# Optimization experiments

Measured on AMD Instinct MI355X. Metric: run time of the kernel, lower is better.

## Reference

```python
"""One inference step of a hybrid flow-matching backbone: DEPTH layers with shared weights serving
(i) a context pass over x_prompt and (ii) a denoising step over x_sample.

Layer: adaLN-modulated RMSNorm -> four parallel head groups fed by ONE combined input projection
(differential attention | GQA with per-head qk-RMSNorm and 2-D axial rotary, swept in 128-query blocks |
bidirectional S5 complex-diagonal SSM + GLU | multi-head latent attention with decoupled rotary key),
concatenated into ONE output projection, gated residual -> adaLN-modulated RMSNorm -> squared-ReLU MLP,
gated residual. One final RMSNorm. Context tokens use c_ctx and read only context; latent tokens use c
and read context + latent (one softmax over both; SSM latent scans start from the context final states).

Inputs (cache / state layout, leading dim DEC_BATCH):
  x_prompt (BATCH, SEQ, D_MODEL), x_sample (DEC_BATCH, DEC_SEQ, D_MODEL)
  cache_diff_k   (DEC_BATCH, DEPTH, PAST_LEN, DIFF_HEADS, 2*DIFF_QK)
  cache_diff_v   (DEC_BATCH, DEPTH, PAST_LEN, DIFF_HEADS, DIFF_V)
  cache_gqa_k    (DEC_BATCH, DEPTH, PAST_LEN, GQA_KV_HEADS, GQA_HEAD_DIM)
  cache_gqa_v    (DEC_BATCH, DEPTH, PAST_LEN, GQA_KV_HEADS, GQA_HEAD_DIM)
  cache_mla_ckv  (DEC_BATCH, DEPTH, PAST_LEN, MLA_KV_RANK)
  cache_mla_krope(DEC_BATCH, DEPTH, PAST_LEN, MLA_ROPE)
  state_ssm_re / state_ssm_im (DEC_BATCH, DEPTH, 2, SSM_GROUPS, SSM_STATE)  [dir 0 fwd, 1 bwd]
  c (DEC_BATCH, D_MODEL), c_ctx (D_MODEL,), then weights stacked over DEPTH.
Output tuple:
  (y_prompt (BATCH, SEQ, D_MODEL), y_sample (DEC_BATCH, DEC_SEQ, D_MODEL),
   new_diff_k (BATCH, DEPTH, SEQ, DIFF_HEADS, 2*DIFF_QK), new_diff_v (BATCH, DEPTH, SEQ, DIFF_HEADS, DIFF_V),
   new_gqa_k (BATCH, DEPTH, SEQ, GQA_KV_HEADS, GQA_HEAD_DIM), new_gqa_v (same),
   new_mla_ckv (BATCH, DEPTH, SEQ, MLA_KV_RANK), new_mla_krope (BATCH, DEPTH, SEQ, MLA_ROPE),
   new_ssm_re (BATCH, DEPTH, 2, SSM_GROUPS, SSM_STATE), new_ssm_im (same))
"""
import math
import jax, jax.numpy as jnp
from jax import lax
import numpy as np

D_MODEL = 1024
BATCH = 32
SEQ = 256
DEPTH = 2
DEC_BATCH = 4
DEC_SEQ = 1024
PAST_LEN = 512

GRID_W = 64
QUERY_BLOCK = 128
ROPE_THETA = 10000.0
EPS = 1e-6
DIFF_HEADS = 4
DIFF_QK = 32
DIFF_V = 64
GQA_HEADS = 4
GQA_KV_HEADS = 2
GQA_HEAD_DIM = 64
SSM_WIDTH = 256
SSM_GROUP = 16
SSM_GROUPS = SSM_WIDTH // SSM_GROUP
SSM_STATE = 64
MLA_HEADS = 4
MLA_Q_RANK = 192
MLA_KV_RANK = 128
MLA_NOPE = 64
MLA_ROPE = 32
MLA_V = 64
MIX_WIDTH = DIFF_HEADS * DIFF_V + GQA_HEADS * GQA_HEAD_DIM + SSM_WIDTH + MLA_HEADS * MLA_V
IN_SIZES = (DIFF_HEADS * 2 * DIFF_QK, DIFF_HEADS * 2 * DIFF_QK, DIFF_HEADS * DIFF_V,
            GQA_HEADS * GQA_HEAD_DIM, GQA_KV_HEADS * GQA_HEAD_DIM, GQA_KV_HEADS * GQA_HEAD_DIM,
            SSM_WIDTH, MLA_Q_RANK, MLA_KV_RANK, MLA_ROPE)
IN_COLS = sum(IN_SIZES)
D_FF = 4 * D_MODEL
N_MOD = 6


F32 = jnp.float32


def rmsnorm(x, g):
    xf = x.astype(F32)
    y = xf * lax.rsqrt(jnp.mean(xf * xf, axis=-1, keepdims=True) + EPS)
    return (y * g.astype(F32)).astype(x.dtype)


def rope_angles(t, rot_dim):
    rows = t // GRID_W
    row = jnp.repeat(jnp.arange(rows), GRID_W).astype(F32)
    col = jnp.tile(jnp.arange(GRID_W), rows).astype(F32)
    n = rot_dim // 4
    freq = ROPE_THETA ** (-jnp.arange(n, dtype=F32) / n)
    return row[:, None] * freq, col[:, None] * freq


def apply_rope2d(x, ang_row, ang_col):
    shape = (x.shape[1],) + (1,) * (x.ndim - 3) + (ang_row.shape[-1],)
    half = x.shape[-1] // 2
    xf = x.astype(F32)

    def rot(part, ang):
        cos = jnp.cos(ang).reshape(shape)
        sin = jnp.sin(ang).reshape(shape)
        x1, x2 = jnp.split(part, 2, axis=-1)
        return jnp.concatenate([x1 * cos - x2 * sin, x1 * sin + x2 * cos], axis=-1)

    out = jnp.concatenate([rot(xf[..., :half], ang_row), rot(xf[..., half:], ang_col)], axis=-1)
    return out.astype(x.dtype)


def attend(q, k, v, scale):
    b, tq, hq, dk = q.shape
    hkv = k.shape[2]
    g = hq // hkv
    dv = v.shape[-1]
    qb = min(QUERY_BLOCK, tq)
    nb = tq // qb
    qs = (q.astype(F32) * scale).reshape(b, nb, qb, hkv, g, dk).transpose(1, 0, 2, 3, 4, 5)
    kf = k.astype(F32)
    vf = v.astype(F32)

    def block(qblk):
        s = jnp.einsum('bqhgd,bkhd->bhgqk', qblk, kf)
        p = jax.nn.softmax(s, axis=-1)
        return jnp.einsum('bhgqk,bkhd->bqhgd', p, vf)

    o = lax.map(block, qs)
    return o.transpose(1, 0, 2, 3, 4, 5).reshape(b, tq, hq, dv)


def diff_attention(q, k, v, p, lam_init):
    lam = (jnp.exp(jnp.sum(p['diff_lq1'].astype(F32) * p['diff_lk1'].astype(F32)))
           - jnp.exp(jnp.sum(p['diff_lq2'].astype(F32) * p['diff_lk2'].astype(F32))) + lam_init)
    scale = DIFF_QK ** -0.5
    o1 = attend(q[..., 0, :], k[..., 0, :], v, scale)
    o2 = attend(q[..., 1, :], k[..., 1, :], v, scale)
    o = rmsnorm(o1 - lam * o2, p['diff_subln_g']) * (1.0 - lam_init)
    return o.reshape(o.shape[0], o.shape[1], -1)


def mla_expand(ckv_n, k_rope, w_ukv):
    b, t, _ = ckv_n.shape
    kv = (ckv_n @ w_ukv).reshape(b, t, MLA_HEADS, MLA_NOPE + MLA_V)
    k_nope, v = kv[..., :MLA_NOPE], kv[..., MLA_NOPE:]
    k_r = jnp.broadcast_to(k_rope[:, :, None, :], (b, t, MLA_HEADS, MLA_ROPE)).astype(k_nope.dtype)
    return jnp.concatenate([k_nope, k_r], axis=-1), v


def _linrec(e1, e2):
    a1, b1 = e1
    a2, b2 = e2
    return a1 * a2, a2 * b1 + b2


def ssm_scan(u, a_re, a_im, log_dt, b_re, b_im, c_re, c_im, h0):
    lam = lax.complex(a_re.astype(F32), a_im.astype(F32))
    dt = jnp.exp(log_dt.astype(F32))[:, None]
    a_bar = jnp.exp(lam * dt)
    b_bar = ((a_bar - 1.0) / lam)[..., None] * lax.complex(b_re.astype(F32), b_im.astype(F32))
    c_mat = lax.complex(c_re.astype(F32), c_im.astype(F32))
    bu = jnp.einsum('gpc,btgc->btgp', b_bar, u.astype(jnp.complex64))
    bu = bu.at[:, 0].add(a_bar * h0)
    a_seq = jnp.broadcast_to(a_bar, bu.shape)
    _, h = lax.associative_scan(_linrec, (a_seq, bu), axis=1)
    y = jnp.einsum('gcp,btgp->btgc', c_mat, h).real
    return y, h[:, -1]


def ssm_mixer(u, h0_re, h0_im, p):
    b, t, _ = u.shape
    uf = u.astype(F32).reshape(b, t, SSM_GROUPS, SSM_GROUP)
    h0 = lax.complex(h0_re.astype(F32), h0_im.astype(F32))
    ys, finals = [], []
    for d in range(2):
        ud = uf if d == 0 else jnp.flip(uf, axis=1)
        y, h_last = ssm_scan(ud, p['ssm_a_re'][d], p['ssm_a_im'][d], p['ssm_log_dt'][d],
                             p['ssm_b_re'][d], p['ssm_b_im'][d], p['ssm_c_re'][d], p['ssm_c_im'][d],
                             h0[:, d])
        ys.append(y if d == 0 else jnp.flip(y, axis=1))
        finals.append(h_last)
    y = ys[0] + ys[1] + uf * p['ssm_d'].astype(F32).reshape(SSM_GROUPS, SSM_GROUP)
    g = jax.nn.gelu(y.reshape(b, t, SSM_WIDTH))
    z = g @ p['ssm_w_glu'].astype(F32)
    out = z[..., :SSM_WIDTH] * jax.nn.sigmoid(z[..., SSM_WIDTH:])
    h_fin = jnp.stack(finals, axis=1)
    return out, h_fin.real, h_fin.imag


def token_mixers(h, p, lam_init, ctx, angs):
    b, t, _ = h.shape
    idx = np.cumsum(IN_SIZES)[:-1].tolist()
    dq, dk, dv, gq, gk, gv, u, cq, ckv, kr = jnp.split(h @ p['w_in'], idx, axis=-1)
    dq = dq.reshape(b, t, DIFF_HEADS, 2, DIFF_QK)
    dk = dk.reshape(b, t, DIFF_HEADS, 2, DIFF_QK)
    dv = dv.reshape(b, t, DIFF_HEADS, DIFF_V)
    gq = rmsnorm(gq.reshape(b, t, GQA_HEADS, GQA_HEAD_DIM), p['gqa_qn_g'])
    gk = rmsnorm(gk.reshape(b, t, GQA_KV_HEADS, GQA_HEAD_DIM), p['gqa_kn_g'])
    gv = gv.reshape(b, t, GQA_KV_HEADS, GQA_HEAD_DIM)
    ckv_n = rmsnorm(ckv, p['mla_kvn_g'])
    mq = (rmsnorm(cq, p['mla_qn_g']) @ p['mla_w_uq']).reshape(b, t, MLA_HEADS, MLA_NOPE + MLA_ROPE)
    own = (dk.reshape(b, t, DIFF_HEADS, 2 * DIFF_QK), dv, gk, gv, ckv_n, kr)
    if angs is not None:
        a_diff, a_gqa, a_mla = angs
        dq = apply_rope2d(dq, *a_diff)
        dk = apply_rope2d(dk, *a_diff)
        gq = apply_rope2d(gq, *a_gqa)
        gk = apply_rope2d(gk, *a_gqa)
        mq = jnp.concatenate([mq[..., :MLA_NOPE], apply_rope2d(mq[..., MLA_NOPE:], *a_mla)], axis=-1)
        kr = apply_rope2d(kr, *a_mla)
    mk, mv = mla_expand(ckv_n, kr, p['mla_w_ukv'])
    if ctx is None:
        h0_re = jnp.zeros((b, 2, SSM_GROUPS, SSM_STATE), F32)
        h0_im = jnp.zeros((b, 2, SSM_GROUPS, SSM_STATE), F32)
    else:
        c_dk, c_dv, c_gk, c_gv, c_ckv, c_kr, h0_re, h0_im = ctx
        dk = jnp.concatenate([c_dk.reshape(b, -1, DIFF_HEADS, 2, DIFF_QK), dk], axis=1)
        dv = jnp.concatenate([c_dv, dv], axis=1)
        gk = jnp.concatenate([c_gk, gk], axis=1)
        gv = jnp.concatenate([c_gv, gv], axis=1)
        c_mk, c_mv = mla_expand(c_ckv, c_kr, p['mla_w_ukv'])
        mk = jnp.concatenate([c_mk, mk], axis=1)
        mv = jnp.concatenate([c_mv, mv], axis=1)
    o_diff = diff_attention(dq, dk, dv, p, lam_init)
    o_gqa = attend(gq, gk, gv, GQA_HEAD_DIM ** -0.5).reshape(b, t, -1)
    o_ssm, hT_re, hT_im = ssm_mixer(u, h0_re, h0_im, p)
    o_mla = attend(mq, mk, mv, (MLA_NOPE + MLA_ROPE) ** -0.5).reshape(b, t, -1)
    mixed = jnp.concatenate([o_diff, o_gqa, o_ssm, o_mla], axis=-1).astype(h.dtype)
    return mixed @ p['w_out'], own + (hT_re, hT_im)


def sq_relu_mlp(h, p):
    a = jax.nn.relu(h @ p['mlp_w1'])
    return (a * a) @ p['mlp_w2']


def adaln(cond, p):
    return jax.nn.silu(cond.astype(F32)) @ p['w_ada'] + p['b_ada']


def layer(x, mod, p, lam_init, ctx, angs):
    sh1, sc1, g1, sh2, sc2, g2 = jnp.split(mod.astype(x.dtype), N_MOD, axis=-1)
    h = rmsnorm(x, p['norm1_g']) * (1.0 + sc1) + sh1
    mix, st = token_mixers(h, p, lam_init, ctx, angs)
    x = x + g1 * mix
    h = rmsnorm(x, p['norm2_g']) * (1.0 + sc2) + sh2
    x = x + g2 * sq_relu_mlp(h, p)
    return x, st


def setup_inputs(seed: int = 0) -> dict:
    key = jax.random.key(seed)
    ks = iter(jax.random.split(key, 64))
    L, G, P, C = DEPTH, SSM_GROUPS, SSM_STATE, SSM_GROUP

    def nrm(shape, scale=1.0):
        return jax.random.normal(next(ks), shape, F32) * scale

    def gain(shape):
        return 1.0 + nrm(shape, 0.02)

    return {
        'x_prompt': nrm((BATCH, SEQ, D_MODEL)),
        'x_sample': nrm((DEC_BATCH, DEC_SEQ, D_MODEL)),
        'cache_diff_k': nrm((DEC_BATCH, L, PAST_LEN, DIFF_HEADS, 2 * DIFF_QK)),
        'cache_diff_v': nrm((DEC_BATCH, L, PAST_LEN, DIFF_HEADS, DIFF_V)),
        'cache_gqa_k': nrm((DEC_BATCH, L, PAST_LEN, GQA_KV_HEADS, GQA_HEAD_DIM)),
        'cache_gqa_v': nrm((DEC_BATCH, L, PAST_LEN, GQA_KV_HEADS, GQA_HEAD_DIM)),
        'cache_mla_ckv': nrm((DEC_BATCH, L, PAST_LEN, MLA_KV_RANK)),
        'cache_mla_krope': nrm((DEC_BATCH, L, PAST_LEN, MLA_ROPE)),
        'state_ssm_re': nrm((DEC_BATCH, L, 2, G, P), 0.3),
        'state_ssm_im': nrm((DEC_BATCH, L, 2, G, P), 0.3),
        'c': nrm((DEC_BATCH, D_MODEL)),
        'c_ctx': nrm((D_MODEL,)),
        'norm1_g': gain((L, D_MODEL)),
        'norm2_g': gain((L, D_MODEL)),
        'w_ada': nrm((L, D_MODEL, N_MOD * D_MODEL), 0.5 * D_MODEL ** -0.5),
        'b_ada': nrm((L, N_MOD * D_MODEL), 0.02),
        'w_in': nrm((L, D_MODEL, IN_COLS), D_MODEL ** -0.5),
        'w_out': nrm((L, MIX_WIDTH, D_MODEL), MIX_WIDTH ** -0.5),
        'diff_lq1': nrm((L, DIFF_QK), 0.1),
        'diff_lk1': nrm((L, DIFF_QK), 0.1),
        'diff_lq2': nrm((L, DIFF_QK), 0.1),
        'diff_lk2': nrm((L, DIFF_QK), 0.1),
        'diff_subln_g': gain((L, DIFF_V)),
        'gqa_qn_g': gain((L, GQA_HEAD_DIM)),
        'gqa_kn_g': gain((L, GQA_HEAD_DIM)),
        'ssm_a_re': -0.5 + nrm((L, 2, G, P), 0.01),
        'ssm_a_im': math.pi * jnp.arange(P, dtype=F32) + nrm((L, 2, G, P), 0.01),
        'ssm_log_dt': jax.random.uniform(next(ks), (L, 2, G), F32, math.log(1e-3), math.log(1e-1)),
        'ssm_b_re': nrm((L, 2, G, P, C), (2 * C) ** -0.5),
        'ssm_b_im': nrm((L, 2, G, P, C), (2 * C) ** -0.5),
        'ssm_c_re': nrm((L, 2, G, C, P), (2 * P) ** -0.5),
        'ssm_c_im': nrm((L, 2, G, C, P), (2 * P) ** -0.5),
        'ssm_d': nrm((L, SSM_WIDTH)),
        'ssm_w_glu': nrm((L, SSM_WIDTH, 2 * SSM_WIDTH), SSM_WIDTH ** -0.5),
        'mla_qn_g': gain((L, MLA_Q_RANK)),
        'mla_kvn_g': gain((L, MLA_KV_RANK)),
        'mla_w_uq': nrm((L, MLA_Q_RANK, MLA_HEADS * (MLA_NOPE + MLA_ROPE)), MLA_Q_RANK ** -0.5),
        'mla_w_ukv': nrm((L, MLA_KV_RANK, MLA_HEADS * (MLA_NOPE + MLA_V)), MLA_KV_RANK ** -0.5),
        'mlp_w1': nrm((L, D_MODEL, D_FF), D_MODEL ** -0.5),
        'mlp_w2': nrm((L, D_FF, D_MODEL), D_FF ** -0.5),
        'final_norm_g': gain((D_MODEL,)),
    }


def reference(x_prompt, x_sample, cache_diff_k, cache_diff_v, cache_gqa_k, cache_gqa_v, cache_mla_ckv,
              cache_mla_krope, state_ssm_re, state_ssm_im, c, c_ctx, norm1_g, norm2_g, w_ada, b_ada, w_in,
              w_out, diff_lq1, diff_lk1, diff_lq2, diff_lk2, diff_subln_g, gqa_qn_g, gqa_kn_g, ssm_a_re,
              ssm_a_im, ssm_log_dt, ssm_b_re, ssm_b_im, ssm_c_re, ssm_c_im, ssm_d, ssm_w_glu, mla_qn_g,
              mla_kvn_g, mla_w_uq, mla_w_ukv, mlp_w1, mlp_w2, final_norm_g):
    layers = [dict(norm1_g=norm1_g[l], norm2_g=norm2_g[l], w_ada=w_ada[l], b_ada=b_ada[l], w_in=w_in[l],
                   w_out=w_out[l], diff_lq1=diff_lq1[l], diff_lk1=diff_lk1[l], diff_lq2=diff_lq2[l],
                   diff_lk2=diff_lk2[l], diff_subln_g=diff_subln_g[l], gqa_qn_g=gqa_qn_g[l],
                   gqa_kn_g=gqa_kn_g[l], ssm_a_re=ssm_a_re[l], ssm_a_im=ssm_a_im[l],
                   ssm_log_dt=ssm_log_dt[l], ssm_b_re=ssm_b_re[l], ssm_b_im=ssm_b_im[l],
                   ssm_c_re=ssm_c_re[l], ssm_c_im=ssm_c_im[l], ssm_d=ssm_d[l], ssm_w_glu=ssm_w_glu[l],
                   mla_qn_g=mla_qn_g[l], mla_kvn_g=mla_kvn_g[l], mla_w_uq=mla_w_uq[l],
                   mla_w_ukv=mla_w_ukv[l], mlp_w1=mlp_w1[l], mlp_w2=mlp_w2[l])
              for l in range(DEPTH)]
    lam_inits = [0.8 - 0.6 * math.exp(-0.3 * l) for l in range(DEPTH)]

    x = x_prompt
    ctx_states = []
    for l in range(DEPTH):
        p = layers[l]
        x, st = layer(x, adaln(c_ctx, p)[None, None], p, lam_inits[l], None, None)
        ctx_states.append(st)
    y_prompt = rmsnorm(x, final_norm_g)

    t_lat = x_sample.shape[1]
    angs = (rope_angles(t_lat, DIFF_QK), rope_angles(t_lat, GQA_HEAD_DIM), rope_angles(t_lat, MLA_ROPE))
    x = x_sample
    for l in range(DEPTH):
        p = layers[l]
        ctx = (cache_diff_k[:, l], cache_diff_v[:, l], cache_gqa_k[:, l], cache_gqa_v[:, l],
               cache_mla_ckv[:, l], cache_mla_krope[:, l], state_ssm_re[:, l], state_ssm_im[:, l])
        x, _ = layer(x, adaln(c, p)[:, None], p, lam_inits[l], ctx, angs)
    y_sample = rmsnorm(x, final_norm_g)

    new_diff_k = jnp.stack([s[0] for s in ctx_states], axis=1)
    new_diff_v = jnp.stack([s[1] for s in ctx_states], axis=1)
    new_gqa_k = jnp.stack([s[2] for s in ctx_states], axis=1)
    new_gqa_v = jnp.stack([s[3] for s in ctx_states], axis=1)
    new_mla_ckv = jnp.stack([s[4] for s in ctx_states], axis=1)
    new_mla_krope = jnp.stack([s[5] for s in ctx_states], axis=1)
    new_ssm_re = jnp.stack([s[6] for s in ctx_states], axis=1)
    new_ssm_im = jnp.stack([s[7] for s in ctx_states], axis=1)
    return (y_prompt, y_sample, new_diff_k, new_diff_v, new_gqa_k, new_gqa_v, new_mla_ckv, new_mla_krope,
            new_ssm_re, new_ssm_im)
```

## Files before the change

### kernel.hip

```cpp
#include <hip/hip_runtime.h>
#include <hip/hip_cooperative_groups.h>
#include <cstdio>
namespace cg = cooperative_groups;

#ifndef MEGA
#define MEGA 1
#endif

#define DI __device__ __forceinline__
typedef unsigned short u16;
typedef __attribute__((ext_vector_type(8))) short bf16x8;
typedef __attribute__((ext_vector_type(4))) short bf16x4;
typedef __attribute__((ext_vector_type(2))) __bf16 bf2_t;
typedef __attribute__((ext_vector_type(2))) float f32x2;
typedef __attribute__((ext_vector_type(4))) float f32x4;
typedef __attribute__((ext_vector_type(16))) float f32x16;
typedef __attribute__((ext_vector_type(4))) unsigned u32x4;
typedef __attribute__((ext_vector_type(2))) unsigned u32x2;

#define MFMA32(a, b, c) __builtin_amdgcn_mfma_f32_32x32x16_bf16((a), (b), (c), 0, 0, 0)
#define MFMA16(a, b, c) __builtin_amdgcn_mfma_f32_16x16x32_bf16((a), (b), (c), 0, 0, 0)

constexpr int NT = 12288;
constexpr int NCTX = 8192;
constexpr int NKR = 14336;
constexpr int NP = 1920;
constexpr float EPSF = 1e-6f;
constexpr float LOG2E = 1.4426950408889634f;

enum { I_XP = 0, I_XS, I_CDK, I_CDV, I_CGK, I_CGV, I_CCKV, I_CKR, I_SRE, I_SIM, I_C, I_CCTX, I_N1G, I_N2G, I_WADA, I_BADA,
       I_WIN, I_WOUT, I_LQ1, I_LK1, I_LQ2, I_LK2, I_SUBLN, I_QNG, I_KNG, I_ARE, I_AIM, I_LOGDT, I_BRE, I_BIM, I_CRE, I_CIM,
       I_SSMD, I_WGLU, I_MQNG, I_MKVNG, I_WUQ, I_WUKV, I_W1, I_W2, I_FNG, N_IN };

constexpr size_t O_Y = 0;
constexpr size_t O_DK = 12582912;
constexpr size_t O_DV = 16777216;
constexpr size_t O_GK = 20971520;
constexpr size_t O_GV = 23068672;
constexpr size_t O_CKV = 25165824;
constexpr size_t O_KR = 27262976;
constexpr size_t O_SRE = 27787264;
constexpr size_t O_SIM = 27918336;

constexpr size_t al256(size_t x) { return (x + 255) & ~(size_t)255; }
constexpr size_t OFF_MOD = 0;
constexpr size_t OFF_CTR = al256(OFF_MOD + 2 * 5 * 6144 * 4);
constexpr size_t OFF_BAR = al256(OFF_CTR + 256);
constexpr size_t OFF_ROPE = al256(OFF_BAR + 3456 * 4);
constexpr size_t OFF_ABAR = al256(OFF_ROPE + 2 * 64 * 16 * 8);
constexpr size_t OFF_ATAB = al256(OFF_ABAR + 64 * 64 * 8);
constexpr size_t OFF_CTAB = al256(OFF_ATAB + 64 * 128 * 16 * 2);
constexpr size_t OFF_WIN = al256(OFF_CTAB + 64 * 16 * 128 * 2);
constexpr size_t OFF_WOUT = al256(OFF_WIN + (size_t)2 * 1920 * 1024 * 2);
constexpr size_t OFF_W1 = al256(OFF_WOUT + (size_t)2 * 1024 * 1024 * 2);
constexpr size_t OFF_W2 = al256(OFF_W1 + (size_t)2 * 4096 * 1024 * 2);
constexpr size_t OFF_WUQ = al256(OFF_W2 + (size_t)2 * 4096 * 1024 * 2);
constexpr size_t OFF_WUKV = al256(OFF_WUQ + (size_t)2 * 384 * 192 * 2);
constexpr size_t OFF_WGLU = al256(OFF_WUKV + (size_t)2 * 512 * 128 * 2);
constexpr size_t OFF_H = al256(OFF_WGLU + (size_t)2 * 512 * 256 * 2);
constexpr size_t OFF_MIXED = OFF_H;
constexpr size_t OFF_BIG = al256(OFF_H + (size_t)NT * 1024 * 2);
constexpr size_t OFF_PROJ = OFF_BIG;
constexpr size_t OFF_DQ = al256(OFF_PROJ + (size_t)NT * NP * 4);
constexpr size_t OFF_DKB = al256(OFF_DQ + (size_t)NT * 256 * 2);
constexpr size_t OFF_DVT = al256(OFF_DKB + (size_t)NKR * 256 * 2);
constexpr size_t OFF_GQ = al256(OFF_DVT + (size_t)NKR * 256 * 2);
constexpr size_t OFF_GKB = al256(OFF_GQ + (size_t)NT * 256 * 2);
constexpr size_t OFF_GVT = al256(OFF_GKB + (size_t)NKR * 128 * 2);
constexpr size_t OFF_MQ = al256(OFF_GVT + (size_t)NKR * 128 * 2);
constexpr size_t OFF_MKB = al256(OFF_MQ + (size_t)NT * 384 * 2);
constexpr size_t OFF_MVT = al256(OFF_MKB + (size_t)NKR * 384 * 2);
constexpr size_t OFF_CQN = al256(OFF_MVT + (size_t)NKR * 256 * 2);
constexpr size_t OFF_CKVN = al256(OFF_CQN + (size_t)NT * 192 * 2);
constexpr size_t OFF_YBUF = al256(OFF_CKVN + (size_t)NKR * 128 * 2);
constexpr size_t OFF_END1 = al256(OFF_YBUF + (size_t)2 * NT * 256 * 4);
constexpr size_t OFF_A = OFF_BIG;
constexpr size_t OFF_END2 = al256(OFF_A + (size_t)NT * 4096 * 2);
constexpr size_t WS_NEED = OFF_END1 > OFF_END2 ? OFF_END1 : OFF_END2;
static_assert(WS_NEED <= (size_t)256 * 1024 * 1024, "workspace over 256 MiB");

constexpr int LDS_BYTES = 2 * 2 * 128 * 72 * 2;

struct P {
  const float* in[N_IN];
  float* out;
  char* ws;
};

DI unsigned pack2(float a, float b) { f32x2 v = {a, b}; return __builtin_bit_cast(unsigned, __builtin_convertvector(v, bf2_t)); }
DI u16 f2bf(float a) { return (u16)(pack2(a, 0.f) & 0xffffu); }
DI bf16x8 pack8(f32x4 a, f32x4 b) {
  u32x4 r = {pack2(a[0], a[1]), pack2(a[2], a[3]), pack2(b[0], b[1]), pack2(b[2], b[3])};
  return __builtin_bit_cast(bf16x8, r);
}
DI u32x2 pack4(f32x4 a) { u32x2 r = {pack2(a[0], a[1]), pack2(a[2], a[3])}; return r; }
DI int get_tid() { int t = threadIdx.x; asm volatile("" : "+v"(t)); return t; }
DI float fexp2(float x) { return __builtin_amdgcn_exp2f(x); }
DI float frcp(float x) { return __builtin_amdgcn_rcpf(x); }
DI float fsigmoid(float w) { return frcp(1.f + fexp2(-w * LOG2E)); }
DI float gelu_tanh(float x) { return x * fsigmoid(1.5957691216057308f * (x + 0.044715f * x * x * x)); }
DI float wave_sum(float v) {
#pragma unroll
  for (int o = 32; o >= 1; o >>= 1) v += __shfl_xor(v, o);
  return v;
}
DI void wave_lds_fence() {
  asm volatile("s_waitcnt lgkmcnt(0)" ::: "memory");
  __builtin_amdgcn_wave_barrier();
}
DI int fetch_item(int* ctr, int lane) {
  int v = 0;
  if (lane == 0) v = atomicAdd(ctr, 1);
  return __builtin_amdgcn_readfirstlane(v);
}
DI size_t vt_off(int b_all, int head, int H) {
  if (b_all < 32) return ((size_t)(b_all * H + head) * 64) * 256;
  return (size_t)32 * H * 64 * 256 + ((size_t)((b_all - 32) * H + head) * 64) * 1536;
}
DI int mod_index(int row) { return row < NCTX ? 0 : 1 + ((row - NCTX) >> 10); }

DI void transpose_tile(const float* __restrict__ src, u16* __restrict__ dst, int K, int N, int k0, int n0, bool glu, float* t) {
  const int tid = get_tid();
  const int tx = tid & 15, ty = tid >> 4;
#pragma unroll
  for (int i = 0; i < 4; ++i) {
    int kk = ty + 16 * i;
    int n = n0 + 4 * tx;
    f32x4 v = {0.f, 0.f, 0.f, 0.f};
    if (n < N) v = *(const f32x4*)(src + (size_t)(k0 + kk) * N + n);
    t[kk * 65 + 4 * tx + 0] = v[0];
    t[kk * 65 + 4 * tx + 1] = v[1];
    t[kk * 65 + 4 * tx + 2] = v[2];
    t[kk * 65 + 4 * tx + 3] = v[3];
  }
  __syncthreads();
#pragma unroll
  for (int i = 0; i < 2; ++i) {
    int c = tid + 256 * i;
    int nn = c >> 3, kc = (c & 7) * 8;
    f32x4 a, b;
#pragma unroll
    for (int e = 0; e < 4; ++e) { a[e] = t[(kc + e) * 65 + nn]; b[e] = t[(kc + 4 + e) * 65 + nn]; }
    int n = n0 + nn;
    int drow = n;
    if (glu) { drow = (n < 256) ? ((n >> 5) * 64 + (n & 31)) : (((n - 256) >> 5) * 64 + 32 + (n & 31)); }
    *(bf16x8*)(dst + (size_t)drow * K + k0 + kc) = pack8(a, b);
  }
  __syncthreads();
}

DI void prologue(const P& p, char* smem) {
  const int tid = get_tid();
  float* fs = (float*)smem;
  constexpr int N_ADA = 384, N_TAB = 64, N_MISC = 1, N_TR = 5700;
  constexpr int TOTAL = N_ADA + N_TAB + N_MISC;
  for (int it = blockIdx.x; it < TOTAL; it += gridDim.x) {
    if (it < N_ADA) {
      const int l = it / 192, ch = it % 192;
      float* sc = fs;
      float* red = fs + 5 * 1024;
      for (int i = tid; i < 5 * 1024; i += 256) {
        int m = i >> 10, k = i & 1023;
        float c = (m == 0) ? p.in[I_CCTX][k] : p.in[I_C][(m - 1) * 1024 + k];
        sc[i] = c * fsigmoid(c);
      }
      __syncthreads();
      const int col = tid & 31, kg = tid >> 5;
      const float* w = p.in[I_WADA] + ((size_t)l * 1024 + kg * 128) * 6144 + ch * 32 + col;
      float a0 = 0, a1 = 0, a2 = 0, a3 = 0, a4 = 0;
#pragma unroll 16
      for (int k = 0; k < 128; ++k) {
        float wv = w[(size_t)k * 6144];
        int kk = kg * 128 + k;
        a0 += sc[kk] * wv; a1 += sc[1024 + kk] * wv; a2 += sc[2048 + kk] * wv; a3 += sc[3072 + kk] * wv; a4 += sc[4096 + kk] * wv;
      }
      red[(kg * 5 + 0) * 32 + col] = a0; red[(kg * 5 + 1) * 32 + col] = a1; red[(kg * 5 + 2) * 32 + col] = a2;
      red[(kg * 5 + 3) * 32 + col] = a3; red[(kg * 5 + 4) * 32 + col] = a4;
      __syncthreads();
      if (tid < 160) {
        int m = tid >> 5, c2 = tid & 31;
        float s = 0;
#pragma unroll
        for (int g = 0; g < 8; ++g) s += red[(g * 5 + m) * 32 + c2];
        int n = ch * 32 + c2;
        s += p.in[I_BADA][l * 6144 + n];
        ((float*)(p.ws + OFF_MOD))[((size_t)l * 5 + m) * 6144 + n] = s;
      }
      __syncthreads();
    } else if (it < N_ADA + N_TAB) {
      const int idx = it - N_ADA;
      if (tid < 64) {
        const int pp = tid;
        float are = p.in[I_ARE][idx * 64 + pp], aim = p.in[I_AIM][idx * 64 + pp];
        float dt = expf(p.in[I_LOGDT][idx]);
        float zr = are * dt, zi = aim * dt;
        float e = expf(zr);
        float abr = e * cosf(zi), abi = e * sinf(zi);
        float d2 = are * are + aim * aim;
        float nr = abr - 1.f, ni = abi;
        float qr = (nr * are + ni * aim) / d2, qi = (ni * are - nr * aim) / d2;
        u16* at = (u16*)(p.ws + OFF_ATAB) + (size_t)idx * 128 * 16;
        u16* ct = (u16*)(p.ws + OFF_CTAB) + (size_t)idx * 16 * 128;
        for (int c = 0; c < 16; ++c) {
          float bre = p.in[I_BRE][((size_t)idx * 64 + pp) * 16 + c], bim = p.in[I_BIM][((size_t)idx * 64 + pp) * 16 + c];
          at[(2 * pp) * 16 + c] = f2bf(qr * bre - qi * bim);
          at[(2 * pp + 1) * 16 + c] = f2bf(qr * bim + qi * bre);
          float cre = p.in[I_CRE][((size_t)idx * 16 + c) * 64 + pp], cim = p.in[I_CIM][((size_t)idx * 16 + c) * 64 + pp];
          ct[c * 128 + 2 * pp] = f2bf(cre);
          ct[c * 128 + 2 * pp + 1] = f2bf(-cim);
        }
        float* ab = (float*)(p.ws + OFF_ABAR) + ((size_t)idx * 64 + pp) * 2;
        ab[0] = abr; ab[1] = abi;
      }
    } else if (it < N_ADA + N_TAB + N_MISC) {
      f32x2* tab = (f32x2*)(p.ws + OFF_ROPE);
      for (int i = tid; i < 2 * 64 * 16; i += 256) {
        int kind = i >> 10, pos = (i >> 4) & 63, fi = i & 15;
        int n = kind ? 16 : 8;
        float freq = expf(-(float)(fi % n) / (float)n * 9.210340371976184f);
        float ang = (float)pos * freq;
        f32x2 cs = {cosf(ang), sinf(ang)};
        tab[i] = cs;
      }
      if (tid < 64) ((int*)(p.ws + OFF_CTR))[tid] = 0;
    }
  }
  struct TrD { const float* src; u16* dst; int K, N, k0, n0; bool glu; };
  auto decode = [&](int tt) {
    TrD d; d.glu = false;
    const int l = tt / 2850;
    int r = tt % 2850; int kt, nt;
    if (r < 480) { d.src = p.in[I_WIN] + (size_t)l * 1024 * 1888; d.dst = (u16*)(p.ws + OFF_WIN) + (size_t)l * 1920 * 1024; d.K = 1024; d.N = 1888; kt = r / 30; nt = r % 30; }
    else if (r < 736) { r -= 480; d.src = p.in[I_WOUT] + (size_t)l * 1024 * 1024; d.dst = (u16*)(p.ws + OFF_WOUT) + (size_t)l * 1024 * 1024; d.K = 1024; d.N = 1024; kt = r / 16; nt = r % 16; }
    else if (r < 1760) { r -= 736; d.src = p.in[I_W1] + (size_t)l * 1024 * 4096; d.dst = (u16*)(p.ws + OFF_W1) + (size_t)l * 4096 * 1024; d.K = 1024; d.N = 4096; kt = r / 64; nt = r % 64; }
    else if (r < 2784) { r -= 1760; d.src = p.in[I_W2] + (size_t)l * 4096 * 1024; d.dst = (u16*)(p.ws + OFF_W2) + (size_t)l * 1024 * 4096; d.K = 4096; d.N = 1024; kt = r / 16; nt = r % 16; }
    else if (r < 2802) { r -= 2784; d.src = p.in[I_WUQ] + (size_t)l * 192 * 384; d.dst = (u16*)(p.ws + OFF_WUQ) + (size_t)l * 384 * 192; d.K = 192; d.N = 384; kt = r / 6; nt = r % 6; }
    else if (r < 2818) { r -= 2802; d.src = p.in[I_WUKV] + (size_t)l * 128 * 512; d.dst = (u16*)(p.ws + OFF_WUKV) + (size_t)l * 512 * 128; d.K = 128; d.N = 512; kt = r / 8; nt = r % 8; }
    else { r -= 2818; d.src = p.in[I_WGLU] + (size_t)l * 256 * 512; d.dst = (u16*)(p.ws + OFF_WGLU) + (size_t)l * 512 * 256; d.K = 256; d.N = 512; kt = r / 8; nt = r % 8; d.glu = true; }
    d.k0 = kt * 64; d.n0 = nt * 64;
    return d;
  };
  const int tx = tid & 15, ty = tid >> 4;
  auto tload = [&](const TrD& d, f32x4 (&v)[4]) {
#pragma unroll
    for (int i = 0; i < 4; ++i) {
      const int kk = ty + 16 * i, n = d.n0 + 4 * tx;
      f32x4 z = {0.f, 0.f, 0.f, 0.f};
      v[i] = (n < d.N) ? *(const f32x4*)(d.src + (size_t)(d.k0 + kk) * d.N + n) : z;
    }
  };
  const int tb = (int)gridDim.x - 1 - (int)blockIdx.x;
  if (tb < N_TR) {
    TrD cur = decode(tb);
    f32x4 cv[4];
    tload(cur, cv);
    for (int tt = tb; tt < N_TR; tt += gridDim.x) {
      const bool more = tt + (int)gridDim.x < N_TR;
      TrD nxt = decode(more ? tt + (int)gridDim.x : tt);
      f32x4 nv[4];
      if (more) tload(nxt, nv);
#pragma unroll
      for (int i = 0; i < 4; ++i) {
        const int kk = ty + 16 * i;
        fs[kk * 65 + 4 * tx + 0] = cv[i][0]; fs[kk * 65 + 4 * tx + 1] = cv[i][1]; fs[kk * 65 + 4 * tx + 2] = cv[i][2]; fs[kk * 65 + 4 * tx + 3] = cv[i][3];
      }
      __syncthreads();
#pragma unroll
      for (int i = 0; i < 2; ++i) {
        const int c = tid + 256 * i, nn = c >> 3, kc = (c & 7) * 8;
        f32x4 a, b;
#pragma unroll
        for (int e = 0; e < 4; ++e) { a[e] = fs[(kc + e) * 65 + nn]; b[e] = fs[(kc + 4 + e) * 65 + nn]; }
        const int n = cur.n0 + nn;
        int drow = n;
        if (cur.glu) drow = (n < 256) ? ((n >> 5) * 64 + (n & 31)) : (((n - 256) >> 5) * 64 + 32 + (n & 31));
        *(bf16x8*)(cur.dst + (size_t)drow * cur.K + cur.k0 + kc) = pack8(a, b);
      }
      __syncthreads();
      cur = nxt;
      if (more) {
#pragma unroll
        for (int i = 0; i < 4; ++i) cv[i] = nv[i];
      }
    }
  }
}

DI const float* x_row_src(const P& p, int layer, int row) {
  if (layer == 0) return row < NCTX ? p.in[I_XP] + (size_t)row * 1024 : p.in[I_XS] + (size_t)(row - NCTX) * 1024;
  return p.out + (size_t)row * 1024;
}
DI void norm_phase(const P& p, int layer, int which) {
  const int tid_ = get_tid();
  const int lane = tid_ & 63;
  const int gw = blockIdx.x * 4 + (tid_ >> 6), nw = gridDim.x * 4;
  auto src_of = [&](int row) { return (which == 0) ? x_row_src(p, layer, row) : (const float*)(p.out + (size_t)row * 1024); };
  f32x4 v[4];
  if (gw < NT) {
    const float* xs = src_of(gw);
#pragma unroll
    for (int i = 0; i < 4; ++i) v[i] = *(const f32x4*)(xs + (i * 64 + lane) * 4);
  }
  for (int row = gw; row < NT; row += nw) {
    f32x4 nv[4];
    const bool more = row + nw < NT;
    if (more) {
      const float* xs = src_of(row + nw);
#pragma unroll
      for (int i = 0; i < 4; ++i) nv[i] = *(const f32x4*)(xs + (i * 64 + lane) * 4);
    }
    float ss = 0;
#pragma unroll
    for (int i = 0; i < 4; ++i) ss += v[i][0] * v[i][0] + v[i][1] * v[i][1] + v[i][2] * v[i][2] + v[i][3] * v[i][3];
    ss = wave_sum(ss);
    const float r = rsqrtf(ss * (1.f / 1024.f) + EPSF);
    if (which == 2) {
      f32x4 g[4];
#pragma unroll
      for (int i = 0; i < 4; ++i) g[i] = *(const f32x4*)(p.in[I_FNG] + (i * 64 + lane) * 4);
#pragma unroll
      for (int i = 0; i < 4; ++i) {
        int e = (i * 64 + lane) * 4;
        f32x4 o = v[i] * r * g[i];
        *(f32x4*)(p.out + (size_t)row * 1024 + e) = o;
      }
    } else {
      const float* gn = p.in[which == 0 ? I_N1G : I_N2G] + layer * 1024;
      const float* md = (const float*)(p.ws + OFF_MOD) + ((size_t)layer * 5 + mod_index(row)) * 6144 + (which == 0 ? 0 : 3072);
      u16* h = (u16*)(p.ws + OFF_H) + (size_t)row * 1024;
      f32x4 g[4], sh[4], sc[4];
#pragma unroll
      for (int i = 0; i < 4; ++i) {
        int e = (i * 64 + lane) * 4;
        g[i] = *(const f32x4*)(gn + e);
        sh[i] = *(const f32x4*)(md + e);
        sc[i] = *(const f32x4*)(md + 1024 + e);
      }
      if (which == 0 && layer == 0) {
#pragma unroll
        for (int i = 0; i < 4; ++i) *(f32x4*)(p.out + (size_t)row * 1024 + (i * 64 + lane) * 4) = v[i];
      }
#pragma unroll
      for (int i = 0; i < 4; ++i) {
        int e = (i * 64 + lane) * 4;
        f32x4 o = v[i] * r * g[i] * (1.f + sc[i]) + sh[i];
        *(u32x2*)(h + e) = pack4(o);
      }
    }
    if (more) {
#pragma unroll
      for (int i = 0; i < 4; ++i) v[i] = nv[i];
    }
  }
}

template <int AMODE>
DI u32x4 load_a(const P& p, int layer, const u16* A, int lda, int row, int k) {
  if (AMODE == 0) {
    return *(const u32x4*)(A + (size_t)row * lda + k);
  } else {
    const float* y0 = (const float*)(p.ws + OFF_YBUF) + (size_t)row * 256 + k;
    const float* y1 = y0 + (size_t)NT * 256;
    const float* u = (const float*)(p.ws + OFF_PROJ) + (size_t)row * NP + 1280 + k;
    const float* d = p.in[I_SSMD] + layer * 256 + k;
    f32x4 r0, r1;
#pragma unroll
    for (int hh = 0; hh < 2; ++hh) {
      f32x4 a = *(const f32x4*)(y0 + 4 * hh), b = *(const f32x4*)(y1 + 4 * hh), c = *(const f32x4*)(u + 4 * hh), dd = *(const f32x4*)(d + 4 * hh);
      f32x4 s = a + b + c * dd;
      f32x4 g = {gelu_tanh(s[0]), gelu_tanh(s[1]), gelu_tanh(s[2]), gelu_tanh(s[3])};
      if (hh == 0) r0 = g; else r1 = g;
    }
    return __builtin_bit_cast(u32x4, pack8(r0, r1));
  }
}

template <int AMODE>
DI void gemm_core(const P& p, int layer, const u16* __restrict__ A, int lda, const u16* __restrict__ Bt, int K, int m0, int n0, char* smem,
                  f32x16 (&acc)[2][2]) {
  const int tid = get_tid(), lane = tid & 63, wave = tid >> 6, wm = wave >> 1, wn = wave & 1, l32 = lane & 31, hh = lane >> 5;
  u16* As = (u16*)smem;
  u16* Bs = As + 2 * 128 * 72;
#pragma unroll
  for (int bi = 0; bi < 2; ++bi)
#pragma unroll
    for (int bj = 0; bj < 2; ++bj)
#pragma unroll
      for (int r = 0; r < 16; ++r) acc[bi][bj][r] = 0.f;
  u32x4 ra[4], rb[4];
  const int nk = K / 64;
#pragma unroll
  for (int i = 0; i < 4; ++i) {
    int c = tid + 256 * i, r = c >> 3, kc = (c & 7) * 8;
    ra[i] = load_a<AMODE>(p, layer, A, lda, m0 + r, kc);
    rb[i] = *(const u32x4*)(Bt + (size_t)(n0 + r) * K + kc);
  }
#pragma unroll
  for (int i = 0; i < 4; ++i) {
    int c = tid + 256 * i, r = c >> 3, kc = (c & 7) * 8;
    *(u32x4*)(As + r * 72 + kc) = ra[i];
    *(u32x4*)(Bs + r * 72 + kc) = rb[i];
  }
  __syncthreads();
  for (int kt = 0; kt < nk; ++kt) {
    const int buf = kt & 1;
    const bool more = (kt + 1 < nk);
    if (more) {
      const int k0 = (kt + 1) * 64;
#pragma unroll
      for (int i = 0; i < 4; ++i) {
        int c = tid + 256 * i, r = c >> 3, kc = (c & 7) * 8;
        ra[i] = load_a<AMODE>(p, layer, A, lda, m0 + r, k0 + kc);
        rb[i] = *(const u32x4*)(Bt + (size_t)(n0 + r) * K + k0 + kc);
      }
    }
    const u16* as = As + buf * 128 * 72 + (wm * 64 + l32) * 72 + hh * 8;
    const u16* bs = Bs + buf * 128 * 72 + (wn * 64 + l32) * 72 + hh * 8;
#pragma unroll
    for (int ks = 0; ks < 4; ++ks) {
      bf16x8 a0 = *(const bf16x8*)(as + ks * 16);
      bf16x8 a1 = *(const bf16x8*)(as + 32 * 72 + ks * 16);
      bf16x8 b0 = *(const bf16x8*)(bs + ks * 16);
      bf16x8 b1 = *(const bf16x8*)(bs + 32 * 72 + ks * 16);
      acc[0][0] = MFMA32(a0, b0, acc[0][0]);
      acc[0][1] = MFMA32(a0, b1, acc[0][1]);
      acc[1][0] = MFMA32(a1, b0, acc[1][0]);
      acc[1][1] = MFMA32(a1, b1, acc[1][1]);
    }
    if (more) {
      const int nb = buf ^ 1;
#pragma unroll
      for (int i = 0; i < 4; ++i) {
        int c = tid + 256 * i, r = c >> 3, kc = (c & 7) * 8;
        *(u32x4*)(As + nb * 128 * 72 + r * 72 + kc) = ra[i];
        *(u32x4*)(Bs + nb * 128 * 72 + r * 72 + kc) = rb[i];
      }
    }
    __syncthreads();
  }
}

#define LAS3 __attribute__((address_space(3)))
DI void stage_tile_dma(const u16* __restrict__ G, int ld, int row0, int k0, char* lds, int tid) {
#pragma unroll
  for (int i = 0; i < 4; ++i) {
    const int q = tid + 256 * i, r = q >> 3, c = (q & 7) ^ ((r >> 1) & 7);
    __builtin_amdgcn_global_load_lds((const unsigned*)(G + (size_t)(row0 + r) * ld + k0 + c * 8), (LAS3 unsigned*)(lds + q * 16), 16, 0, 0);
  }
}

struct TD { const u16* A; const u16* B; int lda, ldb, k0, nk, m0, n0; };
DI void stage_td(const TD& d, int kt, char* stage_base, int tid) {
  stage_tile_dma(d.A, d.lda, d.m0, d.k0 + kt * 64, stage_base, tid);
  stage_tile_dma(d.B, d.ldb, d.n0, d.k0 + kt * 64, stage_base + 16384, tid);
}
DI void gemm_stream(const TD& cur, bool has_next, const TD& nxt, char* smem, int& buf, f32x16 (&acc)[2][2]) {
  const int tid = get_tid(), lane = tid & 63, wave = tid >> 6, wm = wave >> 1, wn = wave & 1, l32 = lane & 31, hh = lane >> 5;
#pragma unroll
  for (int bi = 0; bi < 2; ++bi)
#pragma unroll
    for (int bj = 0; bj < 2; ++bj)
#pragma unroll
      for (int r = 0; r < 16; ++r) acc[bi][bj][r] = 0.f;
  const int swz = (l32 >> 1) & 7;
  const int arow = (wm * 64 + l32) * 128, brow = (wn * 64 + l32) * 128;
  const int c0 = ((0 + hh) ^ swz) * 16, c1 = ((2 + hh) ^ swz) * 16, c2 = ((4 + hh) ^ swz) * 16, c3 = ((6 + hh) ^ swz) * 16;
  asm volatile("s_waitcnt vmcnt(0)" ::: "memory");
  __syncthreads();
  const int nk = cur.nk;
  for (int kt = 0; kt < nk; ++kt) {
    if (kt + 1 < nk) stage_td(cur, kt + 1, smem + (buf ^ 1) * 32768, tid);
    else if (has_next) stage_td(nxt, 0, smem + (buf ^ 1) * 32768, tid);
    const char* as = smem + buf * 32768 + arow;
    const char* bs = smem + buf * 32768 + 16384 + brow;
    bf16x8 fa0[2], fa1[2], fb0[2], fb1[2];
    fa0[0] = *(const bf16x8*)(as + c0); fa1[0] = *(const bf16x8*)(as + 4096 + c0);
    fb0[0] = *(const bf16x8*)(bs + c0); fb1[0] = *(const bf16x8*)(bs + 4096 + c0);
#pragma unroll
    for (int ks = 0; ks < 4; ++ks) {
      const int cb = ks & 1, nb = cb ^ 1;
      if (ks < 3) {
        const int co = (ks == 0) ? c1 : (ks == 1) ? c2 : c3;
        fa0[nb] = *(const bf16x8*)(as + co); fa1[nb] = *(const bf16x8*)(as + 4096 + co);
        fb0[nb] = *(const bf16x8*)(bs + co); fb1[nb] = *(const bf16x8*)(bs + 4096 + co);
      }
      __builtin_amdgcn_s_setprio(1);
      acc[0][0] = MFMA32(fa0[cb], fb0[cb], acc[0][0]);
      acc[0][1] = MFMA32(fa0[cb], fb1[cb], acc[0][1]);
      acc[1][0] = MFMA32(fa1[cb], fb0[cb], acc[1][0]);
      acc[1][1] = MFMA32(fa1[cb], fb1[cb], acc[1][1]);
      __builtin_amdgcn_s_setprio(0);
    }
    buf ^= 1;
    if (kt + 1 < nk) {
      asm volatile("s_waitcnt vmcnt(0)" ::: "memory");
      __syncthreads();
    }
  }
}

#define EPI_IDX                                                                                        \
  const int tid = get_tid(), lane = tid & 63, wave = tid >> 6, wm = wave >> 1, wn = wave & 1, l32 = lane & 31, hh = lane >> 5; \
  (void)tid; (void)lane; (void)wave; (void)wm; (void)wn; (void)l32; (void)hh;
DI int crow(int r, int hh) { return (r & 3) + 8 * (r >> 2) + 4 * hh; }

DI void phase_g1(const P& p, int layer, char* smem) {
  EPI_IDX
  const u16* A = (const u16*)(p.ws + OFF_H);
  const u16* Bt = (const u16*)(p.ws + OFF_WIN) + (size_t)layer * 1920 * 1024;
  float* proj = (float*)(p.ws + OFF_PROJ);
  constexpr int MT = NT / 128, NTL = NP / 128;
  const int xcd_ = blockIdx.x & 7, xj_ = blockIdx.x >> 3, xn_ = gridDim.x >> 3;
  constexpr int MPX = MT / 8;
  auto tile_at = [&](int u) { TD d; d.A = A; d.B = Bt; d.lda = 1024; d.ldb = 1024; d.k0 = 0; d.nk = 16; d.m0 = (xcd_ * MPX + u % MPX) * 128; d.n0 = (u / MPX) * 128; return d; };
  int buf = 0;
  TD cur = tile_at(xj_ < MPX * NTL ? xj_ : 0);
  if (xj_ < MPX * NTL) stage_td(cur, 0, smem, tid);
  for (int u = xj_; u < MPX * NTL; u += xn_) {
    const bool has_next = (u + xn_ < MPX * NTL);
    const TD nxt = tile_at(has_next ? u + xn_ : u);
    const int m0 = cur.m0, n0 = cur.n0;
    f32x16 acc[2][2];
    gemm_stream(cur, has_next, nxt, smem, buf, acc);
    cur = nxt;
    const bool lat = m0 >= NCTX;
    const int b_all = lat ? 32 + ((m0 - NCTX) >> 10) : (m0 >> 8);
    const int nkk = lat ? 1536 : 256;
#pragma unroll
    for (int bi = 0; bi < 2; ++bi)
#pragma unroll
      for (int bj = 0; bj < 2; ++bj) {
        const int rb = m0 + wm * 64 + bi * 32;
        const int cb = n0 + wn * 64 + bj * 32;
        const int col = cb + l32;
#pragma unroll
        for (int r = 0; r < 16; ++r) proj[(size_t)(rb + crow(r, hh)) * NP + col] = acc[bi][bj][r];
        const bool isdv = (cb >= 512 && cb < 768), isgv = (cb >= 1152 && cb < 1280);
        if (isdv || isgv) {
          u16* vt; int f;
          if (isdv) { f = col - 512; vt = (u16*)(p.ws + OFF_DVT) + vt_off(b_all, f >> 6, 4); }
          else { f = col - 1152; vt = (u16*)(p.ws + OFF_GVT) + vt_off(b_all, f >> 6, 2); }
          vt += (size_t)(f & 63) * nkk;
#pragma unroll
          for (int j = 0; j < 4; ++j) {
            int row = rb + 16 * (j >> 1) + 8 * hh + 4 * (j & 1);
            int key = lat ? 512 + ((row - NCTX) & 1023) : (row & 255);
            f32x4 v = {acc[bi][bj][4 * j], acc[bi][bj][4 * j + 1], acc[bi][bj][4 * j + 2], acc[bi][bj][4 * j + 3]};
            *(u32x2*)(vt + key) = pack4(v);
          }
        }
      }
  }
}

DI void phase_g2(const P& p, int layer, char* smem) {
  EPI_IDX
  constexpr int T_MQ = (NT / 128) * 3, T_MKV = (NKR / 128) * 4, T_GLU = (NT / 128) * 4;
  const f32x2* tab32 = (const f32x2*)(p.ws + OFF_ROPE);
  auto tile_at = [&](int t) {
    TD d; d.k0 = 0;
    if (t < T_MQ) { d.A = (const u16*)(p.ws + OFF_CQN); d.B = (const u16*)(p.ws + OFF_WUQ) + (size_t)layer * 384 * 192; d.lda = 192; d.ldb = 192; d.nk = 3; d.m0 = (t / 3) * 128; d.n0 = (t % 3) * 128; }
    else { const int t2 = t - T_MQ; d.A = (const u16*)(p.ws + OFF_CKVN); d.B = (const u16*)(p.ws + OFF_WUKV) + (size_t)layer * 512 * 128; d.lda = 128; d.ldb = 128; d.nk = 2; d.m0 = (t2 / 4) * 128; d.n0 = (t2 % 4) * 128; }
    return d;
  };
  int buf = 0;
  const int t_first = blockIdx.x;
  TD cur = tile_at(t_first < T_MQ + T_MKV ? t_first : 0);
  if (t_first < T_MQ + T_MKV) stage_td(cur, 0, smem, tid);
  for (int t = blockIdx.x; t < T_MQ + T_MKV; t += gridDim.x) {
    const bool has_next = (t + (int)gridDim.x < T_MQ + T_MKV);
    const TD nxt = tile_at(has_next ? t + (int)gridDim.x : t);
    f32x16 acc[2][2];
    const int m0 = cur.m0, n0 = cur.n0;
    gemm_stream(cur, has_next, nxt, smem, buf, acc);
    cur = nxt;
    if (t < T_MQ) {
      const bool lat = m0 >= NCTX;
      const float scl = 0.10206207261596575f * LOG2E;
      u16* mq = (u16*)(p.ws + OFF_MQ);
#pragma unroll
      for (int bi = 0; bi < 2; ++bi)
#pragma unroll
        for (int bj = 0; bj < 2; ++bj) {
          const int rb = m0 + wm * 64 + bi * 32;
          const int cb = n0 + wn * 64 + bj * 32;
          const int col = cb + l32;
          const bool isrope = lat && ((cb % 96) == 64);
          const int e = l32, w2 = e & 15, fi = w2 & 7;
          const bool isx2 = w2 >= 8, half = e >= 16;
          f32x2 csv[16];
#pragma unroll
          for (int r = 0; r < 16; ++r) {
            const int row = rb + crow(r, hh);
            int tt = (row - NCTX) & 1023;
            int pos = half ? (tt & 63) : (tt >> 6);
            f32x2 one = {1.f, 0.f};
            csv[r] = isrope ? tab32[pos * 16 + fi] : one;
          }
#pragma unroll
          for (int r = 0; r < 16; ++r) {
            float v = acc[bi][bj][r];
            const int row = rb + crow(r, hh);
            if (isrope) {
              float pv = __shfl_xor(v, 8);
              v = v * csv[r][0] + (isx2 ? pv : -pv) * csv[r][1];
            }
            mq[(size_t)row * 384 + col] = f2bf(v * scl);
          }
        }
    } else {
      const int nt = n0 >> 7;
      const bool lat = m0 >= NCTX;
      const int b_all = lat ? 32 + (m0 - NCTX) / 1536 : (m0 >> 8);
      const int nkk = lat ? 1536 : 256;
      const int kbase = lat ? (m0 - NCTX) % 1536 : (m0 & 255);
      const int head = nt;
      u16* mk = (u16*)(p.ws + OFF_MKB);
      u16* mvt = (u16*)(p.ws + OFF_MVT) + vt_off(b_all, head, 4);
#pragma unroll
      for (int bi = 0; bi < 2; ++bi)
#pragma unroll
        for (int bj = 0; bj < 2; ++bj) {
          const int rloc = wm * 64 + bi * 32;
          const int wcol = wn * 64 + bj * 32 + l32;
          if (wn == 0) {
#pragma unroll
            for (int r = 0; r < 16; ++r) mk[(size_t)(m0 + rloc + crow(r, hh)) * 384 + head * 96 + wcol] = f2bf(acc[bi][bj][r]);
          } else {
            u16* vt = mvt + (size_t)(wcol - 64) * nkk + kbase + rloc;
#pragma unroll
            for (int j = 0; j < 4; ++j) {
              f32x4 v = {acc[bi][bj][4 * j], acc[bi][bj][4 * j + 1], acc[bi][bj][4 * j + 2], acc[bi][bj][4 * j + 3]};
              *(u32x2*)(vt + 16 * (j >> 1) + 8 * hh + 4 * (j & 1)) = pack4(v);
            }
          }
        }
    }
  }
  __syncthreads();
  for (int t2 = (int)gridDim.x - 1 - (int)blockIdx.x; t2 < T_GLU; t2 += gridDim.x) {
    {
      f32x16 acc[2][2];
      const int mt = t2 / 4, nt = t2 % 4, m0 = mt * 128, n0 = nt * 128;
      gemm_core<1>(p, layer, nullptr, 0, (const u16*)(p.ws + OFF_WGLU) + (size_t)layer * 512 * 256, 256, m0, n0, smem, acc);
      u16* mixed = (u16*)(p.ws + OFF_MIXED);
      const int q = (n0 + wn * 64) >> 6;
#pragma unroll
      for (int bi = 0; bi < 2; ++bi) {
        const int rb = m0 + wm * 64 + bi * 32;
#pragma unroll
        for (int r = 0; r < 16; ++r) {
          float z = acc[bi][0][r], g = acc[bi][1][r];
          mixed[(size_t)(rb + crow(r, hh)) * 1024 + 512 + q * 32 + l32] = f2bf(z * fsigmoid(g));
        }
      }
    }
  }
}

DI void phase_resid(const P& p, int layer, char* smem, bool is_out) {
  EPI_IDX
  const u16* A = is_out ? (const u16*)(p.ws + OFF_MIXED) : (const u16*)(p.ws + OFF_A);
  const int K = is_out ? 1024 : 4096;
  const u16* Bt = is_out ? (const u16*)(p.ws + OFF_WOUT) + (size_t)layer * 1024 * 1024 : (const u16*)(p.ws + OFF_W2) + (size_t)layer * 1024 * 4096;
  constexpr int MT = NT / 128, NTL = 8, MPX = MT / 8, NU = MPX * NTL;
  const int xcd_ = blockIdx.x & 7, xj_ = blockIdx.x >> 3, xn_ = gridDim.x >> 3;
  auto tile_at = [&](int u) {
    TD d; d.A = A; d.B = Bt; d.lda = K; d.ldb = K; d.nk = K / 64; d.k0 = 0;
    const int v = u;
    d.n0 = (is_out ? v / MPX : v % NTL) * 128;
    d.m0 = (xcd_ * MPX + (is_out ? v % MPX : v / NTL)) * 128;
    return d;
  };
  int buf = 0;
  TD cur = tile_at(xj_ < NU ? xj_ : 0);
  if (xj_ < NU) stage_td(cur, 0, smem, tid);
  for (int u = xj_; u < NU; u += xn_) {
    const bool has_next = (u + xn_ < NU);
    const TD nxt = tile_at(has_next ? u + xn_ : u);
    const int m0 = cur.m0, n0 = cur.n0;
    f32x16 acc[2][2];
    gemm_stream(cur, has_next, nxt, smem, buf, acc);
    cur = nxt;
    const float* gate = (const float*)(p.ws + OFF_MOD) + ((size_t)layer * 5 + mod_index(m0)) * 6144 + (is_out ? 2048 : 5120);
#pragma unroll
    for (int bi = 0; bi < 2; ++bi)
#pragma unroll
      for (int bj = 0; bj < 2; ++bj) {
        const int rb = m0 + wm * 64 + bi * 32;
        const int col = n0 + wn * 64 + bj * 32 + l32;
        const float g = gate[col];
        float rv[16];
#pragma unroll
        for (int r = 0; r < 16; ++r) rv[r] = p.out[(size_t)(rb + crow(r, hh)) * 1024 + col];
#pragma unroll
        for (int r = 0; r < 16; ++r) p.out[(size_t)(rb + crow(r, hh)) * 1024 + col] = rv[r] + g * acc[bi][bj][r];
      }
  }
}

DI void phase_g5(const P& p, int layer, char* smem) {
  EPI_IDX
  const u16* A = (const u16*)(p.ws + OFF_H);
  const u16* Bt = (const u16*)(p.ws + OFF_W1) + (size_t)layer * 4096 * 1024;
  u16* a = (u16*)(p.ws + OFF_A);
  constexpr int MT = NT / 128, NTL = 32;
  const int xcd_ = blockIdx.x & 7, xj_ = blockIdx.x >> 3, xn_ = gridDim.x >> 3;
  constexpr int MPX = MT / 8;
  auto tile_at = [&](int u) { TD d; d.A = A; d.B = Bt; d.lda = 1024; d.ldb = 1024; d.k0 = 0; d.nk = 16; d.m0 = (xcd_ * MPX + u % MPX) * 128; d.n0 = (u / MPX) * 128; return d; };
  int buf = 0;
  TD cur = tile_at(xj_ < MPX * NTL ? xj_ : 0);
  if (xj_ < MPX * NTL) stage_td(cur, 0, smem, tid);
  for (int u = xj_; u < MPX * NTL; u += xn_) {
    const bool has_next = (u + xn_ < MPX * NTL);
    const TD nxt = tile_at(has_next ? u + xn_ : u);
    const int m0 = cur.m0, n0 = cur.n0;
    f32x16 acc[2][2];
    gemm_stream(cur, has_next, nxt, smem, buf, acc);
    cur = nxt;
#pragma unroll
    for (int bi = 0; bi < 2; ++bi)
#pragma unroll
      for (int bj = 0; bj < 2; ++bj) {
        const int rb = m0 + wm * 64 + bi * 32;
        const int col = n0 + wn * 64 + bj * 32 + l32;
#pragma unroll
        for (int r = 0; r < 16; ++r) {
          float v = fmaxf(acc[bi][bj][r], 0.f);
          a[(size_t)(rb + crow(r, hh)) * 4096 + col] = f2bf(v * v);
        }
      }
  }
}

template <int R>
DI f32x4 rope4(f32x4 v, int lane, int t, const f32x2* tab) {
  constexpr int n = R / 4;
  const int e = (lane * 4) % R;
  const int half = e / (R / 2), w = e % (R / 2);
  const bool isx2 = w >= n;
  const int fi = w % n;
  const int pos = half ? (t & 63) : (t >> 6);
  f32x4 o;
#pragma unroll
  for (int i = 0; i < 4; ++i) {
    float pv = __shfl_xor(v[i], n / 4);
    f32x2 cs = tab[pos * 16 + fi + i];
    o[i] = v[i] * cs[0] + (isx2 ? pv : -pv) * cs[1];
  }
  return o;
}

DI void ssm_item(const P& p, int layer, int item, float* lds, int lane) {
  int b_all, r;
  if (item < 128) { b_all = 32 + item / 32; r = item % 32; } else { int it = item - 128; b_all = it / 32; r = it % 32; }
  const int dir = r >> 4, g = r & 15;
  const bool lat = b_all >= 32;
  const int T = lat ? 1024 : 256;
  const int row0 = lat ? NCTX + (b_all - 32) * 1024 : b_all * 256;
  const int tabidx = (layer * 2 + dir) * 16 + g;
  const int l32 = lane & 31, hh = lane >> 5, l16 = lane & 15, q4 = lane >> 4;
  const u16* atab = (const u16*)(p.ws + OFF_ATAB) + (size_t)tabidx * 128 * 16;
  const u16* ctab = (const u16*)(p.ws + OFF_CTAB) + (size_t)tabidx * 16 * 128;
  bf16x8 af[4], cf[4];
#pragma unroll
  for (int blk = 0; blk < 4; ++blk) af[blk] = *(const bf16x8*)(atab + (blk * 32 + l32) * 16 + hh * 8);
#pragma unroll
  for (int kk = 0; kk < 4; ++kk) cf[kk] = *(const bf16x8*)(ctab + l16 * 128 + kk * 32 + q4 * 8);
  const float* ab = (const float*)(p.ws + OFF_ABAR) + ((size_t)tabidx * 64 + lane) * 2;
  const float ar = ab[0], ai = ab[1];
  float hr = 0.f, hi = 0.f;
  if (lat) {
    size_t idx = ((size_t)((b_all - 32) * 2 + layer) * 2 + dir) * 1024 + g * 64 + lane;
    hr = p.in[I_SRE][idx]; hi = p.in[I_SIM][idx];
  }
  const float* proj = (const float*)(p.ws + OFF_PROJ);
  float* ybuf = (float*)(p.ws + OFF_YBUF) + (size_t)dir * NT * 256;
  f32x16 zero16;
#pragma unroll
  for (int i = 0; i < 16; ++i) zero16[i] = 0.f;
  f32x4 u0, u1;
  {
    const int t = dir ? (T - 1 - l32) : l32;
    const float* up = proj + (size_t)(row0 + t) * NP + 1280 + g * 16 + hh * 8;
    u0 = *(const f32x4*)up; u1 = *(const f32x4*)(up + 4);
  }
  for (int ch = 0; ch < T / 32; ++ch) {
    {
      bf16x8 uf = pack8(u0, u1);
      if (ch + 1 < T / 32) {
        const int n = (ch + 1) * 32 + l32;
        const int t = dir ? (T - 1 - n) : n;
        const float* up = proj + (size_t)(row0 + t) * NP + 1280 + g * 16 + hh * 8;
        u0 = *(const f32x4*)up; u1 = *(const f32x4*)(up + 4);
      }
#pragma unroll
      for (int blk = 0; blk < 4; ++blk) {
        f32x16 d = MFMA32(af[blk], uf, zero16);
#pragma unroll
        for (int j = 0; j < 4; ++j) {
          f32x4 v = {d[4 * j], d[4 * j + 1], d[4 * j + 2], d[4 * j + 3]};
          *(f32x4*)(lds + l32 * 132 + blk * 32 + 8 * j + 4 * hh) = v;
        }
      }
    }
    wave_lds_fence();
#pragma unroll
    for (int s = 0; s < 32; ++s) {
      f32x2 bu = *(const f32x2*)(lds + s * 132 + 2 * lane);
      float nr = ar * hr - ai * hi + bu[0];
      float ni = ar * hi + ai * hr + bu[1];
      hr = nr; hi = ni;
      f32x2 hv = {hr, hi};
      *(f32x2*)(lds + s * 132 + 2 * lane) = hv;
    }
    wave_lds_fence();
#pragma unroll
    for (int tb = 0; tb < 2; ++tb) {
      f32x4 y = {0.f, 0.f, 0.f, 0.f};
#pragma unroll
      for (int kk = 0; kk < 4; ++kk) {
        const float* hp = lds + (tb * 16 + l16) * 132 + kk * 32 + q4 * 8;
        f32x4 a0 = *(const f32x4*)hp, a1 = *(const f32x4*)(hp + 4);
        y = MFMA16(cf[kk], pack8(a0, a1), y);
      }
      const int n2 = ch * 32 + tb * 16 + l16;
      const int t2 = dir ? (T - 1 - n2) : n2;
      *(f32x4*)(ybuf + (size_t)(row0 + t2) * 256 + g * 16 + q4 * 4) = y;
    }
    wave_lds_fence();
  }
  if (!lat) {
    size_t idx = ((size_t)(b_all * 2 + layer) * 2 + dir) * 1024 + g * 64 + lane;
    p.out[O_SRE + idx] = hr;
    p.out[O_SIM + idx] = hi;
  }
}

DI void pp_row(const P& p, int layer, int row, int lane) {
  const float* pr = (const float*)(p.ws + OFF_PROJ) + (size_t)row * NP;
  const bool lat = row >= NCTX;
  int b, t, keyrow;
  if (!lat) { b = row >> 8; t = row & 255; keyrow = row; }
  else { int rr = row - NCTX; b = rr >> 10; t = rr & 1023; keyrow = NCTX + b * 1536 + 512 + t; }
  const f32x2* tab32 = (const f32x2*)(p.ws + OFF_ROPE);
  const f32x2* tab64 = tab32 + 64 * 16;
  const size_t orow = (size_t)(b * 2 + layer) * 256 + t;
  const f32x4 z4 = {0.f, 0.f, 0.f, 0.f};
  f32x4 v_dq = *(const f32x4*)(pr + lane * 4);
  f32x4 v_dk = *(const f32x4*)(pr + 256 + lane * 4);
  f32x4 v_dv = *(const f32x4*)(pr + 512 + lane * 4);
  f32x4 v_gq = *(const f32x4*)(pr + 768 + lane * 4);
  f32x4 v_gk = lane < 32 ? *(const f32x4*)(pr + 1024 + lane * 4) : z4;
  f32x4 v_gv = lane < 32 ? *(const f32x4*)(pr + 1152 + lane * 4) : z4;
  f32x4 v_cq = lane < 48 ? *(const f32x4*)(pr + 1536 + lane * 4) : z4;
  f32x4 v_ckv = lane < 32 ? *(const f32x4*)(pr + 1728 + lane * 4) : z4;
  f32x4 v_kr = lane < 8 ? *(const f32x4*)(pr + 1856 + lane * 4) : z4;
  const f32x4 g_q = *(const f32x4*)(p.in[I_QNG] + layer * 64 + (lane & 15) * 4);
  const f32x4 g_k = *(const f32x4*)(p.in[I_KNG] + layer * 64 + (lane & 15) * 4);
  const f32x4 g_cq = lane < 48 ? *(const f32x4*)(p.in[I_MQNG] + layer * 192 + lane * 4) : z4;
  const f32x4 g_ckv = lane < 32 ? *(const f32x4*)(p.in[I_MKVNG] + layer * 128 + lane * 4) : z4;
  f32x2 cs32[4], cs64[4];
  {
    const int e32 = (lane * 4) & 31, w32 = e32 & 15, p32 = (e32 >> 4) ? (t & 63) : (t >> 6), f32i = w32 & 7;
    const int e64 = (lane * 4) & 63, w64 = e64 & 31, p64 = (e64 >> 5) ? (t & 63) : (t >> 6), f64i = w64 & 15;
    const f32x2 one = {1.f, 0.f};
#pragma unroll
    for (int i = 0; i < 4; ++i) {
      cs32[i] = lat ? tab32[p32 * 16 + f32i + i] : one;
      cs64[i] = lat ? tab64[p64 * 16 + f64i + i] : one;
    }
  }
  const bool x2_32 = ((lane * 4) & 15) >= 8, x2_64 = ((lane * 4) & 31) >= 16;
  auto rope32 = [&](f32x4 v) {
    f32x4 o;
#pragma unroll
    for (int i = 0; i < 4; ++i) { float pv = __shfl_xor(v[i], 2); o[i] = v[i] * cs32[i][0] + (x2_32 ? pv : -pv) * cs32[i][1]; }
    return o;
  };
  auto rope64 = [&](f32x4 v) {
    f32x4 o;
#pragma unroll
    for (int i = 0; i < 4; ++i) { float pv = __shfl_xor(v[i], 4); o[i] = v[i] * cs64[i][0] + (x2_64 ? pv : -pv) * cs64[i][1]; }
    return o;
  };
  if (!lat) {
    *(f32x4*)(p.out + O_DK + orow * 256 + lane * 4) = v_dk;
    *(f32x4*)(p.out + O_DV + orow * 256 + lane * 4) = v_dv;
    if (lane < 32) *(f32x4*)(p.out + O_GV + orow * 128 + lane * 4) = v_gv;
    if (lane < 8) *(f32x4*)(p.out + O_KR + orow * 32 + lane * 4) = v_kr;
  }
  {
    f32x4 v = v_dq;
    if (lat) v = rope32(v);
    v = v * (0.17677669529663687f * LOG2E);
    *(u32x2*)((u16*)(p.ws + OFF_DQ) + (size_t)row * 256 + lane * 4) = pack4(v);
  }
  {
    f32x4 v = v_dk;
    if (lat) v = rope32(v);
    *(u32x2*)((u16*)(p.ws + OFF_DKB) + (size_t)keyrow * 256 + lane * 4) = pack4(v);
  }
  {
    f32x4 v = v_gq;
    float ss = v[0] * v[0] + v[1] * v[1] + v[2] * v[2] + v[3] * v[3];
    ss += __shfl_xor(ss, 1); ss += __shfl_xor(ss, 2); ss += __shfl_xor(ss, 4); ss += __shfl_xor(ss, 8);
    float r = rsqrtf(ss * (1.f / 64.f) + EPSF);
    v = v * r * g_q;
    if (lat) v = rope64(v);
    v = v * (0.125f * LOG2E);
    *(u32x2*)((u16*)(p.ws + OFF_GQ) + (size_t)row * 256 + lane * 4) = pack4(v);
  }
  {
    f32x4 v = v_gk;
    float ss = v[0] * v[0] + v[1] * v[1] + v[2] * v[2] + v[3] * v[3];
    ss += __shfl_xor(ss, 1); ss += __shfl_xor(ss, 2); ss += __shfl_xor(ss, 4); ss += __shfl_xor(ss, 8);
    float r = rsqrtf(ss * (1.f / 64.f) + EPSF);
    v = v * r * g_k;
    if (!lat) { if (lane < 32) *(f32x4*)(p.out + O_GK + orow * 128 + lane * 4) = v; }
    else v = rope64(v);
    if (lane < 32) *(u32x2*)((u16*)(p.ws + OFF_GKB) + (size_t)keyrow * 128 + lane * 4) = pack4(v);
  }
  {
    f32x4 v = v_cq;
    float ss = wave_sum(v[0] * v[0] + v[1] * v[1] + v[2] * v[2] + v[3] * v[3]);
    float r = rsqrtf(ss * (1.f / 192.f) + EPSF);
    v = v * r * g_cq;
    if (lane < 48) *(u32x2*)((u16*)(p.ws + OFF_CQN) + (size_t)row * 192 + lane * 4) = pack4(v);
  }
  {
    f32x4 v = v_ckv;
    float ss = wave_sum(v[0] * v[0] + v[1] * v[1] + v[2] * v[2] + v[3] * v[3]);
    float r = rsqrtf(ss * (1.f / 128.f) + EPSF);
    v = v * r * g_ckv;
    if (lane < 32) {
      if (!lat) *(f32x4*)(p.out + O_CKV + orow * 128 + lane * 4) = v;
      *(u32x2*)((u16*)(p.ws + OFF_CKVN) + (size_t)keyrow * 128 + lane * 4) = pack4(v);
    }
  }
  {
    f32x4 v = v_kr;
    if (lat) v = rope32(v);
    if (lane < 8) {
      u32x2 pk = pack4(v);
      u16* mk = (u16*)(p.ws + OFF_MKB) + (size_t)keyrow * 384 + 64 + lane * 4;
#pragma unroll
      for (int hd = 0; hd < 4; ++hd) *(u32x2*)(mk + hd * 96) = pk;
    }
  }
}

DI void pp_cached(const P& p, int layer, int crow_, int lane) {
  const int b = crow_ >> 9, j = crow_ & 511;
  const int keyrow = NCTX + b * 1536 + j;
  const size_t src = (size_t)(b * 2 + layer) * 512 + j;
  const int jp = (j & ~15) | (((j >> 2) & 1) << 3) | (((j >> 3) & 1) << 2) | (j & 3);
  const f32x4 z4 = {0.f, 0.f, 0.f, 0.f};
  const int l31 = lane & 31, l7 = lane & 7;
  f32x4 v_dk = *(const f32x4*)(p.in[I_CDK] + src * 256 + lane * 4);
  f32x4 v_dv = *(const f32x4*)(p.in[I_CDV] + src * 256 + lane * 4);
  f32x4 v_gk = *(const f32x4*)(p.in[I_CGK] + src * 128 + l31 * 4);
  f32x4 v_gv = *(const f32x4*)(p.in[I_CGV] + src * 128 + l31 * 4);
  f32x4 v_ckv = *(const f32x4*)(p.in[I_CCKV] + src * 128 + l31 * 4);
  f32x4 v_kr = *(const f32x4*)(p.in[I_CKR] + src * 32 + l7 * 4);
  (void)z4;
  *(u32x2*)((u16*)(p.ws + OFF_DKB) + (size_t)keyrow * 256 + lane * 4) = pack4(v_dk);
  {
    u16* vt = (u16*)(p.ws + OFF_DVT) + vt_off(32 + b, lane >> 4, 4) + (size_t)((lane & 15) * 4) * 1536 + jp;
#pragma unroll
    for (int i = 0; i < 4; ++i) vt[(size_t)i * 1536] = f2bf(v_dv[i]);
  }
  if (lane < 32) {
    *(u32x2*)((u16*)(p.ws + OFF_GKB) + (size_t)keyrow * 128 + lane * 4) = pack4(v_gk);
    u16* vt = (u16*)(p.ws + OFF_GVT) + vt_off(32 + b, lane >> 4, 2) + (size_t)((lane & 15) * 4) * 1536 + jp;
#pragma unroll
    for (int i = 0; i < 4; ++i) vt[(size_t)i * 1536] = f2bf(v_gv[i]);
    *(u32x2*)((u16*)(p.ws + OFF_CKVN) + (size_t)keyrow * 128 + lane * 4) = pack4(v_ckv);
  }
  if (lane < 8) {
    u32x2 pk = pack4(v_kr);
    u16* mk = (u16*)(p.ws + OFF_MKB) + (size_t)keyrow * 384 + 64 + lane * 4;
#pragma unroll
    for (int hd = 0; hd < 4; ++hd) *(u32x2*)(mk + hd * 96) = pk;
  }
}

DI void phase_pp(const P& p, int layer, char* smem) {
  const int tid_ = get_tid();
  const int lane = tid_ & 63, wave = tid_ >> 6;
  float* lds = (float*)smem + wave * (32 * 132);
  const int gw = blockIdx.x * 4 + wave, nw = gridDim.x * 4;
  constexpr int N_SSM = 1152, N_ROWS = NT + 2048;
  for (int item = gw; item < N_SSM; item += nw) ssm_item(p, layer, item, lds, lane);
  const int rw0 = (nw > 256) ? 128 : 0;
  if (gw >= rw0) {
    for (int row = gw - rw0; row < N_ROWS; row += nw - rw0) {
      if (row < NT) pp_row(p, layer, row, lane);
      else pp_cached(p, layer, row - NT, lane);
    }
  }
}

template <int KW, int DK>
DI void attn_block(const u16* __restrict__ Kg, int ldk, const u16* __restrict__ Vt, int nk, const bf16x8 (&qf)[DK / 16], int kcol, char* smem,
                   int tid, f32x16 (&o)[2], float& lsum) {
  constexpr int KST = KW + 8, KS = DK / 16, KCH = KW / 8, NKC = 64 * KCH / 256;
  const int lane = tid & 63, l32 = lane & 31, hh = lane >> 5;
  u16* Ks = (u16*)smem;
  u16* Vs = Ks + 2 * 64 * KST;
  float m = -1e30f;
  lsum = 0.f;
#pragma unroll
  for (int db = 0; db < 2; ++db)
#pragma unroll
    for (int r = 0; r < 16; ++r) o[db][r] = 0.f;
  u32x4 rk[NKC], rv[2];
  const int nt = nk / 64;
#pragma unroll
  for (int i = 0; i < NKC; ++i) { int c = tid + 256 * i, r = c / KCH, kc = (c % KCH) * 8; rk[i] = *(const u32x4*)(Kg + (size_t)r * ldk + kc); }
#pragma unroll
  for (int i = 0; i < 2; ++i) { int c = tid + 256 * i, r = c >> 3, kc = (c & 7) * 8; rv[i] = *(const u32x4*)(Vt + (size_t)r * nk + kc); }
#pragma unroll
  for (int i = 0; i < NKC; ++i) { int c = tid + 256 * i, r = c / KCH, kc = (c % KCH) * 8; *(u32x4*)(Ks + r * KST + kc) = rk[i]; }
#pragma unroll
  for (int i = 0; i < 2; ++i) { int c = tid + 256 * i, r = c >> 3, kc = (c & 7) * 8; *(u32x4*)(Vs + r * 72 + kc) = rv[i]; }
  __syncthreads();
  for (int t = 0; t < nt; ++t) {
    const int buf = t & 1;
    const bool more = (t + 1 < nt);
    if (more) {
      const int kt = (t + 1) * 64;
#pragma unroll
      for (int i = 0; i < NKC; ++i) { int c = tid + 256 * i, r = c / KCH, kc = (c % KCH) * 8; rk[i] = *(const u32x4*)(Kg + (size_t)(kt + r) * ldk + kc); }
#pragma unroll
      for (int i = 0; i < 2; ++i) { int c = tid + 256 * i, r = c >> 3, kc = (c & 7) * 8; rv[i] = *(const u32x4*)(Vt + (size_t)r * nk + kt + kc); }
    }
    const u16* ks = Ks + buf * 64 * KST + l32 * KST + kcol + hh * 8;
    const u16* vs = Vs + buf * 64 * 72 + l32 * 72 + hh * 8;
    f32x16 sa[2];
#pragma unroll
    for (int kb = 0; kb < 2; ++kb) {
#pragma unroll
      for (int r = 0; r < 16; ++r) sa[kb][r] = 0.f;
#pragma unroll
      for (int s2 = 0; s2 < KS; ++s2) {
        bf16x8 kf = *(const bf16x8*)(ks + kb * 32 * KST + s2 * 16);
        sa[kb] = MFMA32(kf, qf[s2], sa[kb]);
      }
      __builtin_amdgcn_sched_barrier(0);
    }
    float mx = sa[0][0];
#pragma unroll
    for (int r = 1; r < 16; ++r) mx = fmaxf(mx, sa[0][r]);
#pragma unroll
    for (int r = 0; r < 16; ++r) mx = fmaxf(mx, sa[1][r]);
    mx = fmaxf(mx, __shfl_xor(mx, 32));
    const float mn = fmaxf(m, mx);
    const float alpha = fexp2(m - mn);
    m = mn;
    float ps = 0.f;
#pragma unroll
    for (int kb = 0; kb < 2; ++kb)
#pragma unroll
      for (int r = 0; r < 16; ++r) { float e = fexp2(sa[kb][r] - mn); sa[kb][r] = e; ps += e; }
    lsum = lsum * alpha + ps;
#pragma unroll
    for (int db = 0; db < 2; ++db)
#pragma unroll
      for (int r = 0; r < 16; ++r) o[db][r] *= alpha;
#pragma unroll
    for (int s2 = 0; s2 < 4; ++s2) {
      const int kb = s2 >> 1, rb = 8 * (s2 & 1);
      f32x4 p0 = {sa[kb][rb], sa[kb][rb + 1], sa[kb][rb + 2], sa[kb][rb + 3]};
      f32x4 p1 = {sa[kb][rb + 4], sa[kb][rb + 5], sa[kb][rb + 6], sa[kb][rb + 7]};
      bf16x8 pf = pack8(p0, p1);
      bf16x8 v0 = *(const bf16x8*)(vs + s2 * 16);
      bf16x8 v1 = *(const bf16x8*)(vs + 32 * 72 + s2 * 16);
      o[0] = MFMA32(v0, pf, o[0]);
      o[1] = MFMA32(v1, pf, o[1]);
    }
    if (more) {
      const int nb = buf ^ 1;
#pragma unroll
      for (int i = 0; i < NKC; ++i) { int c = tid + 256 * i, r = c / KCH, kc = (c % KCH) * 8; *(u32x4*)(Ks + nb * 64 * KST + r * KST + kc) = rk[i]; }
#pragma unroll
      for (int i = 0; i < 2; ++i) { int c = tid + 256 * i, r = c >> 3, kc = (c & 7) * 8; *(u32x4*)(Vs + nb * 64 * 72 + r * 72 + kc) = rv[i]; }
    }
    __syncthreads();
  }
  lsum += __shfl_xor(lsum, 32);
}

DI void store_o(u16* dst  , const f32x16 (&o)[2], float scale, int hh) {
#pragma unroll
  for (int db = 0; db < 2; ++db)
#pragma unroll
    for (int j = 0; j < 4; ++j) {
      const int dv = db * 32 + 8 * j + 4 * hh;
      f32x4 v = {o[db][4 * j] * scale, o[db][4 * j + 1] * scale, o[db][4 * j + 2] * scale, o[db][4 * j + 3] * scale};
      *(u32x2*)(dst + dv) = pack4(v);
    }
}

DI void attn_item(const P& p, int layer, int item, char* smem, int tid) {
  const int lane = tid & 63, wave = tid >> 6, l32 = lane & 31, hh = lane >> 5;
  bool lat; int kind, b, hd, qblk;
  if (item < 512) {
    lat = true;
    if (item < 256) { kind = 0; b = item >> 6; hd = (item >> 4) & 3; qblk = item & 15; }
    else { int it = item - 256; kind = 1 + (it >> 7); it &= 127; b = it >> 5; hd = (it >> 3) & 3; qblk = it & 7; }
  } else {
    lat = false;
    int it = item - 512;
    if (it < 512) { kind = 0; b = it >> 4; hd = (it >> 2) & 3; qblk = it & 3; }
    else { it -= 512; kind = 1 + (it >> 8); it &= 255; b = it >> 3; hd = (it >> 1) & 3; qblk = it & 1; }
  }
  const int nk = lat ? 1536 : 256;
  const int b_all = lat ? 32 + b : b;
  const int keyrow0 = lat ? NCTX + b * 1536 : b * 256;
  const int tok0 = lat ? NCTX + b * 1024 : b * 256;
  f32x16 o[2]; float ls;
  if (kind == 0) {
    const int ns = wave & 1, qb = wave >> 1;
    const int q0 = tok0 + qblk * 64 + qb * 32;
    const u16* Q = (const u16*)(p.ws + OFF_DQ) + (size_t)(q0 + l32) * 256 + hd * 64 + ns * 32 + hh * 8;
    bf16x8 qf[2];
    qf[0] = *(const bf16x8*)Q; qf[1] = *(const bf16x8*)(Q + 16);
    attn_block<64, 32>((const u16*)(p.ws + OFF_DKB) + (size_t)keyrow0 * 256 + hd * 64, 256, (const u16*)(p.ws + OFF_DVT) + vt_off(b_all, hd, 4), nk, qf, ns * 32,
                       smem, tid, o, ls);
    float d1 = 0.f, d2 = 0.f;
    if (lane < 32) { d1 = p.in[I_LQ1][layer * 32 + lane] * p.in[I_LK1][layer * 32 + lane]; d2 = p.in[I_LQ2][layer * 32 + lane] * p.in[I_LK2][layer * 32 + lane]; }
    d1 = wave_sum(d1); d2 = wave_sum(d2);
    const float lam_init = layer == 0 ? 0.2f : (0.8f - 0.6f * 0.7408182206817179f);
    const float lam = expf(d1) - expf(d2) + lam_init;
    float* cmb = (float*)smem + qb * (64 * 33);
    if (ns == 1) {
      const float sc = lam / ls;
#pragma unroll
      for (int db = 0; db < 2; ++db)
#pragma unroll
        for (int r = 0; r < 16; ++r) cmb[(db * 32 + crow(r, hh)) * 33 + l32] = o[db][r] * sc;
    }
    __syncthreads();
    if (ns == 0) {
      const float i0 = 1.f / ls;
      float ss = 0.f;
#pragma unroll
      for (int db = 0; db < 2; ++db)
#pragma unroll
        for (int r = 0; r < 16; ++r) { float d = o[db][r] * i0 - cmb[(db * 32 + crow(r, hh)) * 33 + l32]; o[db][r] = d; ss += d * d; }
      ss += __shfl_xor(ss, 32);
      const float rr = rsqrtf(ss * (1.f / 64.f) + EPSF) * (1.f - lam_init);
      u16* dst = (u16*)(p.ws + OFF_MIXED) + (size_t)(q0 + l32) * 1024 + hd * 64;
#pragma unroll
      for (int db = 0; db < 2; ++db)
#pragma unroll
        for (int j = 0; j < 4; ++j) {
          const int dv = db * 32 + 8 * j + 4 * hh;
          f32x4 g = *(const f32x4*)(p.in[I_SUBLN] + layer * 64 + dv);
          f32x4 v = {o[db][4 * j] * rr * g[0], o[db][4 * j + 1] * rr * g[1], o[db][4 * j + 2] * rr * g[2], o[db][4 * j + 3] * rr * g[3]};
          *(u32x2*)(dst + dv) = pack4(v);
        }
    }
    __syncthreads();
  } else if (kind == 1) {
    const int q0 = tok0 + qblk * 128 + wave * 32;
    const u16* Q = (const u16*)(p.ws + OFF_GQ) + (size_t)(q0 + l32) * 256 + hd * 64 + hh * 8;
    bf16x8 qf[4];
#pragma unroll
    for (int s2 = 0; s2 < 4; ++s2) qf[s2] = *(const bf16x8*)(Q + s2 * 16);
    attn_block<64, 64>((const u16*)(p.ws + OFF_GKB) + (size_t)keyrow0 * 128 + (hd >> 1) * 64, 128, (const u16*)(p.ws + OFF_GVT) + vt_off(b_all, hd >> 1, 2), nk, qf, 0,
                       smem, tid, o, ls);
    store_o((u16*)(p.ws + OFF_MIXED) + (size_t)(q0 + l32) * 1024 + 256 + hd * 64, o, 1.f / ls, hh);
  } else {
    const int q0 = tok0 + qblk * 128 + wave * 32;
    const u16* Q = (const u16*)(p.ws + OFF_MQ) + (size_t)(q0 + l32) * 384 + hd * 96 + hh * 8;
    bf16x8 qf[6];
#pragma unroll
    for (int s2 = 0; s2 < 6; ++s2) qf[s2] = *(const bf16x8*)(Q + s2 * 16);
    attn_block<96, 96>((const u16*)(p.ws + OFF_MKB) + (size_t)keyrow0 * 384 + hd * 96, 384, (const u16*)(p.ws + OFF_MVT) + vt_off(b_all, hd, 4), nk, qf, 0,
                       smem, tid, o, ls);
    store_o((u16*)(p.ws + OFF_MIXED) + (size_t)(q0 + l32) * 1024 + 768 + hd * 64, o, 1.f / ls, hh);
  }
}

DI void phase_at(const P& p, int layer, char* smem) {
  const int tid = get_tid();
  constexpr int N_ITEMS = 1536;
  if (gridDim.x == 512) {
    const int b = blockIdx.x;
    attn_item(p, layer, b, smem, tid);
    __syncthreads();
    if (b < 256) {
      attn_item(p, layer, 512 + b, smem, tid); __syncthreads();
      attn_item(p, layer, 1024 + b, smem, tid); __syncthreads();
      attn_item(p, layer, 1280 + b, smem, tid); __syncthreads();
    } else if (b < 384) {
      attn_item(p, layer, 512 + 256 + 2 * (b - 256), smem, tid); __syncthreads();
      attn_item(p, layer, 512 + 256 + 2 * (b - 256) + 1, smem, tid); __syncthreads();
    }
  } else {
    for (int item = blockIdx.x; item < N_ITEMS; item += gridDim.x) {
      attn_item(p, layer, item, smem, tid);
      __syncthreads();
    }
  }
}

#define XB_TMO      128
#define XB_XCNT(j)  (256  + 64 * (j))
#define XB_XSUB(j)  (1280 + 64 * (j))
#define XB_XGEN(j)  (2304 + 64 * (j))
#define XB_TOP      3328
#define XB_TOPGEN   3392
#define XCD_BAR_WORDS 3456
#define XB_SPIN_CAP (1u << 22)
#define LAS __attribute__((address_space(3)))
DI unsigned xb_ld(unsigned* p) { return __hip_atomic_load(p, __ATOMIC_RELAXED, __HIP_MEMORY_SCOPE_AGENT); }
DI unsigned xb_add(unsigned* p, unsigned v) { return __hip_atomic_fetch_add(p, v, __ATOMIC_RELAXED, __HIP_MEMORY_SCOPE_AGENT); }
DI unsigned xb_xcc_id() { return (unsigned)__builtin_amdgcn_s_getreg((3 << 11) | 20) & 0xFu; }
#define XB_SPIN(cond, bar) do { unsigned _sp = 0; while (cond) { __builtin_amdgcn_s_sleep(1); \
    if ((++_sp & 255u) == 0u) { if (xb_ld(&(bar)[XB_TMO])) break; if (_sp > XB_SPIN_CAP) { atomicAdd(&(bar)[XB_TMO], 1u); break; } } } } while (0)
struct XcdBarrier { unsigned* bar; unsigned x; volatile LAS unsigned* st; };
DI XcdBarrier xcd_barrier_post(unsigned* bar, volatile LAS unsigned* st) {
  XcdBarrier b; b.bar = bar; b.x = xb_xcc_id(); b.st = st;
  if (threadIdx.x == 0) (void)xb_add(&bar[XB_XCNT(b.x)], 1u);
  return b;
}
DI void xcd_barrier_complete(unsigned* bar, unsigned x, unsigned& nloc, unsigned& nx) {
  const unsigned G = gridDim.x * gridDim.y * gridDim.z;
  unsigned sum, cnt, mine, sp = 0u;
  for (;;) {
    sum = 0u; cnt = 0u; mine = 0u;
#pragma unroll
    for (unsigned j = 0; j < 16; ++j) { const unsigned c = xb_ld(&bar[XB_XCNT(j)]); sum += c; cnt += (c > 0u) ? 1u : 0u; mine = (j == x) ? c : mine; }
    if (sum == G) break;
    __builtin_amdgcn_s_sleep(1);
    if ((++sp & 255u) == 0u) { if (xb_ld(&bar[XB_TMO])) break; if (sp > XB_SPIN_CAP) { atomicAdd(&bar[XB_TMO], 1u); break; } }
  }
  nloc = mine > 0u ? mine : 1u; nx = cnt > 0u ? cnt : 1u;
}
DI void xcd_barrier(const XcdBarrier& b) {
  asm volatile("s_waitcnt vmcnt(0)" ::: "memory");
  __syncthreads();
  if (threadIdx.x == 0) {
    unsigned* bar = b.bar;
    __builtin_amdgcn_s_waitcnt(0);
    unsigned nloc = b.st[0], nx = b.st[1];
    if (nloc == 0u) { xcd_barrier_complete(bar, b.x, nloc, nx); b.st[0] = nloc; b.st[1] = nx; }
    const unsigned old = xb_add(&bar[XB_XSUB(b.x)], 1u);
    const unsigned gen = old / nloc;
    if (old + 1u == (gen + 1u) * nloc) {
      __builtin_amdgcn_fence(__ATOMIC_RELEASE, "agent");
      asm volatile("s_waitcnt vmcnt(0)" ::: "memory");
      const unsigned og = xb_add(&bar[XB_TOP], 1u);
      const unsigned tg = og / nx;
      if (og + 1u == (tg + 1u) * nx) xb_add(&bar[XB_TOPGEN], 1u);
      else XB_SPIN(xb_ld(&bar[XB_TOPGEN]) == tg, bar);
      __builtin_amdgcn_fence(__ATOMIC_ACQUIRE, "agent");
      xb_add(&bar[XB_XGEN(b.x)], 1u);
      asm volatile("s_waitcnt vmcnt(0)" ::: "memory");
    } else {
      XB_SPIN(xb_ld(&bar[XB_XGEN(b.x)]) == gen, bar);
      __builtin_amdgcn_fence(__ATOMIC_ACQUIRE, "agent");
      asm volatile("s_waitcnt vmcnt(0)" ::: "memory");
    }
  }
  __syncthreads();
}

DI void run_phase(const P& p, int ph, int layer, char* smem) {
  switch (ph) {
    case 0: prologue(p, smem); break;
    case 1: norm_phase(p, layer, 0); break;
    case 2: phase_g1(p, layer, smem); break;
    case 3: phase_pp(p, layer, smem); break;
    case 4: phase_g2(p, layer, smem); break;
    case 5: phase_at(p, layer, smem); break;
    case 6: phase_resid(p, layer, smem, true); break;
    case 7: norm_phase(p, layer, 1); break;
    case 8: phase_g5(p, layer, smem); break;
    case 9: phase_resid(p, layer, smem, false); break;
    case 10: norm_phase(p, 0, 2); break;
  }
}

extern __shared__ __attribute__((aligned(16))) char dyn_smem[];

__global__ void __launch_bounds__(256, 2) fwd_mega(P p) {
  if (p.ws == nullptr) { cg::grid_group grid = cg::this_grid(); grid.sync(); }
  volatile LAS unsigned* st = (volatile LAS unsigned*)(dyn_smem + LDS_BYTES);
  if (threadIdx.x == 0) { st[0] = 0u; st[1] = 0u; st[2] = 0u; st[3] = 0u; }
  __syncthreads();
  XcdBarrier xb = xcd_barrier_post((unsigned*)(p.ws + OFF_BAR), st);
  run_phase(p, 0, 0, dyn_smem);
  xcd_barrier(xb);
  for (int l = 0; l < 2; ++l) {
    for (int ph = 1; ph <= 9; ++ph) {
      run_phase(p, ph, l, dyn_smem);
      xcd_barrier(xb);
    }
  }
  run_phase(p, 10, 0, dyn_smem);
}

#if !MEGA
__global__ void __launch_bounds__(256, 2) fwd_phase(P p, int ph, int layer) { run_phase(p, ph, layer, dyn_smem); }
#endif

extern "C" void kernel_launch(void* const* d_in, const int* in_sizes, int n_in, void* d_out, int out_size, void* d_ws, size_t ws_size,
                              hipStream_t stream) {
  static int grid_blocks = 0;
  if (!grid_blocks) {
    int dev = 0, cus = 0, per_cu = 0;
    (void)hipGetDevice(&dev);
    (void)hipDeviceGetAttribute(&cus, hipDeviceAttributeMultiprocessorCount, dev);
    (void)hipFuncSetAttribute((const void*)fwd_mega, hipFuncAttributeMaxDynamicSharedMemorySize, LDS_BYTES + 16);
#if !MEGA
    (void)hipFuncSetAttribute((const void*)fwd_phase, hipFuncAttributeMaxDynamicSharedMemorySize, LDS_BYTES);
#endif
    (void)hipOccupancyMaxActiveBlocksPerMultiprocessor(&per_cu, (const void*)fwd_mega, 256, LDS_BYTES + 16);
    if (per_cu < 1) per_cu = 1;
    if (per_cu > 2) per_cu = 2;
    grid_blocks = cus * per_cu;
    if (ws_size < WS_NEED) fprintf(stderr, "kernel_launch: workspace too small: %zu < %zu\n", ws_size, (size_t)WS_NEED);
  }
  P p{};
  for (int i = 0; i < N_IN; ++i) p.in[i] = (const float*)d_in[i];
  p.out = (float*)d_out;
  p.ws = (char*)d_ws;
#if MEGA
  (void)hipMemsetAsync((char*)d_ws + OFF_BAR, 0, XCD_BAR_WORDS * 4, stream);
  void* args[] = {&p};
  hipError_t e = hipLaunchCooperativeKernel((const void*)fwd_mega, dim3(grid_blocks), dim3(256), args, LDS_BYTES + 16, stream);
  if (e != hipSuccess) fprintf(stderr, "cooperative launch failed: %s (grid %d)\n", hipGetErrorString(e), grid_blocks);
#else
  hipLaunchKernelGGL(fwd_phase, dim3(grid_blocks), dim3(256), LDS_BYTES, stream, p, 0, 0);
  for (int l = 0; l < 2; ++l)
    for (int ph = 1; ph <= 9; ++ph) hipLaunchKernelGGL(fwd_phase, dim3(grid_blocks), dim3(256), LDS_BYTES, stream, p, ph, l);
  hipLaunchKernelGGL(fwd_phase, dim3(grid_blocks), dim3(256), LDS_BYTES, stream, p, 10, 0);
#endif
}
```

Baseline: 1.395 ms.

## Switch megakernel to 512-thread blocks with 256x256 GEMM tiles and larger attention items

Block size goes from 256 to 512 threads with one block per CU. The streamed GEMM tile grows from 128x128 to 256x256, with each wave computing 128x64 through 8 MFMA accumulators, and attention work items cover twice as many queries. The GLU projection GEMM moves into the attention phase, the weight transpose splits into two half-block lanes, and the dead older GEMM path is removed. The aim is more data reuse per LDS stage and fewer tiles and items to schedule, at the cost of lower occupancy, higher register pressure, and poorer load balance with fewer, larger tiles.

```diff
diff --git a/kernel.hip b/kernel.hip
--- a/kernel.hip
+++ b/kernel.hip
@@ -79,7 +79,9 @@
 constexpr size_t WS_NEED = OFF_END1 > OFF_END2 ? OFF_END1 : OFF_END2;
 static_assert(WS_NEED <= (size_t)256 * 1024 * 1024, "workspace over 256 MiB");
 
-constexpr int LDS_BYTES = 2 * 2 * 128 * 72 * 2;
+constexpr int NTHR = 512;
+constexpr int NWV = NTHR / 64;
+constexpr int LDS_BYTES = 8 * 32 * 132 * 4;
 
 struct P {
   const float* in[N_IN];
@@ -118,36 +120,6 @@
   return (size_t)32 * H * 64 * 256 + ((size_t)((b_all - 32) * H + head) * 64) * 1536;
 }
 DI int mod_index(int row) { return row < NCTX ? 0 : 1 + ((row - NCTX) >> 10); }
-
-DI void transpose_tile(const float* __restrict__ src, u16* __restrict__ dst, int K, int N, int k0, int n0, bool glu, float* t) {
-  const int tid = get_tid();
-  const int tx = tid & 15, ty = tid >> 4;
-#pragma unroll
-  for (int i = 0; i < 4; ++i) {
-    int kk = ty + 16 * i;
-    int n = n0 + 4 * tx;
-    f32x4 v = {0.f, 0.f, 0.f, 0.f};
-    if (n < N) v = *(const f32x4*)(src + (size_t)(k0 + kk) * N + n);
-    t[kk * 65 + 4 * tx + 0] = v[0];
-    t[kk * 65 + 4 * tx + 1] = v[1];
-    t[kk * 65 + 4 * tx + 2] = v[2];
-    t[kk * 65 + 4 * tx + 3] = v[3];
-  }
-  __syncthreads();
-#pragma unroll
-  for (int i = 0; i < 2; ++i) {
-    int c = tid + 256 * i;
-    int nn = c >> 3, kc = (c & 7) * 8;
-    f32x4 a, b;
-#pragma unroll
-    for (int e = 0; e < 4; ++e) { a[e] = t[(kc + e) * 65 + nn]; b[e] = t[(kc + 4 + e) * 65 + nn]; }
-    int n = n0 + nn;
-    int drow = n;
-    if (glu) { drow = (n < 256) ? ((n >> 5) * 64 + (n & 31)) : (((n - 256) >> 5) * 64 + 32 + (n & 31)); }
-    *(bf16x8*)(dst + (size_t)drow * K + k0 + kc) = pack8(a, b);
-  }
-  __syncthreads();
-}
 
 DI void prologue(const P& p, char* smem) {
   const int tid = get_tid();
@@ -159,19 +131,19 @@
       const int l = it / 192, ch = it % 192;
       float* sc = fs;
       float* red = fs + 5 * 1024;
-      for (int i = tid; i < 5 * 1024; i += 256) {
+      for (int i = tid; i < 5 * 1024; i += NTHR) {
         int m = i >> 10, k = i & 1023;
         float c = (m == 0) ? p.in[I_CCTX][k] : p.in[I_C][(m - 1) * 1024 + k];
         sc[i] = c * fsigmoid(c);
       }
       __syncthreads();
       const int col = tid & 31, kg = tid >> 5;
-      const float* w = p.in[I_WADA] + ((size_t)l * 1024 + kg * 128) * 6144 + ch * 32 + col;
+      const float* w = p.in[I_WADA] + ((size_t)l * 1024 + kg * 64) * 6144 + ch * 32 + col;
       float a0 = 0, a1 = 0, a2 = 0, a3 = 0, a4 = 0;
 #pragma unroll 16
-      for (int k = 0; k < 128; ++k) {
+      for (int k = 0; k < 64; ++k) {
         float wv = w[(size_t)k * 6144];
-        int kk = kg * 128 + k;
+        int kk = kg * 64 + k;
         a0 += sc[kk] * wv; a1 += sc[1024 + kk] * wv; a2 += sc[2048 + kk] * wv; a3 += sc[3072 + kk] * wv; a4 += sc[4096 + kk] * wv;
       }
       red[(kg * 5 + 0) * 32 + col] = a0; red[(kg * 5 + 1) * 32 + col] = a1; red[(kg * 5 + 2) * 32 + col] = a2;
@@ -181,7 +153,7 @@
         int m = tid >> 5, c2 = tid & 31;
         float s = 0;
 #pragma unroll
-        for (int g = 0; g < 8; ++g) s += red[(g * 5 + m) * 32 + c2];
+        for (int g = 0; g < 16; ++g) s += red[(g * 5 + m) * 32 + c2];
         int n = ch * 32 + c2;
         s += p.in[I_BADA][l * 6144 + n];
         ((float*)(p.ws + OFF_MOD))[((size_t)l * 5 + m) * 6144 + n] = s;
@@ -214,7 +186,7 @@
       }
     } else if (it < N_ADA + N_TAB + N_MISC) {
       f32x2* tab = (f32x2*)(p.ws + OFF_ROPE);
-      for (int i = tid; i < 2 * 64 * 16; i += 256) {
+      for (int i = tid; i < 2 * 64 * 16; i += NTHR) {
         int kind = i >> 10, pos = (i >> 4) & 63, fi = i & 15;
         int n = kind ? 16 : 8;
         float freq = expf(-(float)(fi % n) / (float)n * 9.210340371976184f);
@@ -240,7 +212,9 @@
     d.k0 = kt * 64; d.n0 = nt * 64;
     return d;
   };
-  const int tx = tid & 15, ty = tid >> 4;
+  const int half = tid >> 8, t2 = tid & 255;
+  float* ft = fs + half * (64 * 65);
+  const int tx = t2 & 15, ty = t2 >> 4;
   auto tload = [&](const TrD& d, f32x4 (&v)[4]) {
 #pragma unroll
     for (int i = 0; i < 4; ++i) {
@@ -249,39 +223,44 @@
       v[i] = (n < d.N) ? *(const f32x4*)(d.src + (size_t)(d.k0 + kk) * d.N + n) : z;
     }
   };
-  const int tb = (int)gridDim.x - 1 - (int)blockIdx.x;
-  if (tb < N_TR) {
-    TrD cur = decode(tb);
-    f32x4 cv[4];
-    tload(cur, cv);
-    for (int tt = tb; tt < N_TR; tt += gridDim.x) {
-      const bool more = tt + (int)gridDim.x < N_TR;
-      TrD nxt = decode(more ? tt + (int)gridDim.x : tt);
-      f32x4 nv[4];
-      if (more) tload(nxt, nv);
+  const int nvb = 2 * (int)gridDim.x;
+  const int tb = nvb - 1 - (2 * (int)blockIdx.x + half);
+  const int nrounds = (N_TR + nvb - 1) / nvb;
+  TrD cur = decode(tb < N_TR ? tb : 0);
+  f32x4 cv[4];
+  if (tb < N_TR) tload(cur, cv);
+  for (int j = 0; j < nrounds; ++j) {
+    const int tt = tb + j * nvb;
+    const bool valid = tt < N_TR, more = tt + nvb < N_TR;
+    TrD nxt = decode(more ? tt + nvb : 0);
+    f32x4 nv[4];
+    if (more) tload(nxt, nv);
+    if (valid) {
 #pragma unroll
       for (int i = 0; i < 4; ++i) {
         const int kk = ty + 16 * i;
-        fs[kk * 65 + 4 * tx + 0] = cv[i][0]; fs[kk * 65 + 4 * tx + 1] = cv[i][1]; fs[kk * 65 + 4 * tx + 2] = cv[i][2]; fs[kk * 65 + 4 * tx + 3] = cv[i][3];
-      }
-      __syncthreads();
+        ft[kk * 65 + 4 * tx + 0] = cv[i][0]; ft[kk * 65 + 4 * tx + 1] = cv[i][1]; ft[kk * 65 + 4 * tx + 2] = cv[i][2]; ft[kk * 65 + 4 * tx + 3] = cv[i][3];
+      }
+    }
+    __syncthreads();
+    if (valid) {
 #pragma unroll
       for (int i = 0; i < 2; ++i) {
-        const int c = tid + 256 * i, nn = c >> 3, kc = (c & 7) * 8;
+        const int c = t2 + 256 * i, nn = c >> 3, kc = (c & 7) * 8;
         f32x4 a, b;
 #pragma unroll
-        for (int e = 0; e < 4; ++e) { a[e] = fs[(kc + e) * 65 + nn]; b[e] = fs[(kc + 4 + e) * 65 + nn]; }
+        for (int e = 0; e < 4; ++e) { a[e] = ft[(kc + e) * 65 + nn]; b[e] = ft[(kc + 4 + e) * 65 + nn]; }
         const int n = cur.n0 + nn;
         int drow = n;
         if (cur.glu) drow = (n < 256) ? ((n >> 5) * 64 + (n & 31)) : (((n - 256) >> 5) * 64 + 32 + (n & 31));
         *(bf16x8*)(cur.dst + (size_t)drow * cur.K + cur.k0 + kc) = pack8(a, b);
       }
-      __syncthreads();
-      cur = nxt;
-      if (more) {
-#pragma unroll
-        for (int i = 0; i < 4; ++i) cv[i] = nv[i];
-      }
+    }
+    __syncthreads();
+    cur = nxt;
+    if (more) {
+#pragma unroll
+      for (int i = 0; i < 4; ++i) cv[i] = nv[i];
     }
   }
 }
@@ -293,7 +272,7 @@
 DI void norm_phase(const P& p, int layer, int which) {
   const int tid_ = get_tid();
   const int lane = tid_ & 63;
-  const int gw = blockIdx.x * 4 + (tid_ >> 6), nw = gridDim.x * 4;
+  const int gw = blockIdx.x * NWV + (tid_ >> 6), nw = gridDim.x * NWV;
   auto src_of = [&](int row) { return (which == 0) ? x_row_src(p, layer, row) : (const float*)(p.out + (size_t)row * 1024); };
   f32x4 v[4];
   if (gw < NT) {
@@ -354,141 +333,58 @@
   }
 }
 
-template <int AMODE>
-DI u32x4 load_a(const P& p, int layer, const u16* A, int lda, int row, int k) {
-  if (AMODE == 0) {
-    return *(const u32x4*)(A + (size_t)row * lda + k);
-  } else {
-    const float* y0 = (const float*)(p.ws + OFF_YBUF) + (size_t)row * 256 + k;
-    const float* y1 = y0 + (size_t)NT * 256;
-    const float* u = (const float*)(p.ws + OFF_PROJ) + (size_t)row * NP + 1280 + k;
-    const float* d = p.in[I_SSMD] + layer * 256 + k;
-    f32x4 r0, r1;
-#pragma unroll
-    for (int hh = 0; hh < 2; ++hh) {
-      f32x4 a = *(const f32x4*)(y0 + 4 * hh), b = *(const f32x4*)(y1 + 4 * hh), c = *(const f32x4*)(u + 4 * hh), dd = *(const f32x4*)(d + 4 * hh);
-      f32x4 s = a + b + c * dd;
-      f32x4 g = {gelu_tanh(s[0]), gelu_tanh(s[1]), gelu_tanh(s[2]), gelu_tanh(s[3])};
-      if (hh == 0) r0 = g; else r1 = g;
-    }
-    return __builtin_bit_cast(u32x4, pack8(r0, r1));
-  }
-}
-
-template <int AMODE>
-DI void gemm_core(const P& p, int layer, const u16* __restrict__ A, int lda, const u16* __restrict__ Bt, int K, int m0, int n0, char* smem,
-                  f32x16 (&acc)[2][2]) {
-  const int tid = get_tid(), lane = tid & 63, wave = tid >> 6, wm = wave >> 1, wn = wave & 1, l32 = lane & 31, hh = lane >> 5;
-  u16* As = (u16*)smem;
-  u16* Bs = As + 2 * 128 * 72;
-#pragma unroll
-  for (int bi = 0; bi < 2; ++bi)
-#pragma unroll
-    for (int bj = 0; bj < 2; ++bj)
-#pragma unroll
-      for (int r = 0; r < 16; ++r) acc[bi][bj][r] = 0.f;
-  u32x4 ra[4], rb[4];
-  const int nk = K / 64;
-#pragma unroll
-  for (int i = 0; i < 4; ++i) {
-    int c = tid + 256 * i, r = c >> 3, kc = (c & 7) * 8;
-    ra[i] = load_a<AMODE>(p, layer, A, lda, m0 + r, kc);
-    rb[i] = *(const u32x4*)(Bt + (size_t)(n0 + r) * K + kc);
-  }
-#pragma unroll
-  for (int i = 0; i < 4; ++i) {
-    int c = tid + 256 * i, r = c >> 3, kc = (c & 7) * 8;
-    *(u32x4*)(As + r * 72 + kc) = ra[i];
-    *(u32x4*)(Bs + r * 72 + kc) = rb[i];
-  }
-  __syncthreads();
-  for (int kt = 0; kt < nk; ++kt) {
-    const int buf = kt & 1;
-    const bool more = (kt + 1 < nk);
-    if (more) {
-      const int k0 = (kt + 1) * 64;
-#pragma unroll
-      for (int i = 0; i < 4; ++i) {
-        int c = tid + 256 * i, r = c >> 3, kc = (c & 7) * 8;
-        ra[i] = load_a<AMODE>(p, layer, A, lda, m0 + r, k0 + kc);
-        rb[i] = *(const u32x4*)(Bt + (size_t)(n0 + r) * K + k0 + kc);
-      }
-    }
-    const u16* as = As + buf * 128 * 72 + (wm * 64 + l32) * 72 + hh * 8;
-    const u16* bs = Bs + buf * 128 * 72 + (wn * 64 + l32) * 72 + hh * 8;
-#pragma unroll
-    for (int ks = 0; ks < 4; ++ks) {
-      bf16x8 a0 = *(const bf16x8*)(as + ks * 16);
-      bf16x8 a1 = *(const bf16x8*)(as + 32 * 72 + ks * 16);
-      bf16x8 b0 = *(const bf16x8*)(bs + ks * 16);
-      bf16x8 b1 = *(const bf16x8*)(bs + 32 * 72 + ks * 16);
-      acc[0][0] = MFMA32(a0, b0, acc[0][0]);
-      acc[0][1] = MFMA32(a0, b1, acc[0][1]);
-      acc[1][0] = MFMA32(a1, b0, acc[1][0]);
-      acc[1][1] = MFMA32(a1, b1, acc[1][1]);
-    }
-    if (more) {
-      const int nb = buf ^ 1;
-#pragma unroll
-      for (int i = 0; i < 4; ++i) {
-        int c = tid + 256 * i, r = c >> 3, kc = (c & 7) * 8;
-        *(u32x4*)(As + nb * 128 * 72 + r * 72 + kc) = ra[i];
-        *(u32x4*)(Bs + nb * 128 * 72 + r * 72 + kc) = rb[i];
-      }
-    }
-    __syncthreads();
-  }
-}
-
 #define LAS3 __attribute__((address_space(3)))
 DI void stage_tile_dma(const u16* __restrict__ G, int ld, int row0, int k0, char* lds, int tid) {
 #pragma unroll
   for (int i = 0; i < 4; ++i) {
-    const int q = tid + 256 * i, r = q >> 3, c = (q & 7) ^ ((r >> 1) & 7);
+    const int q = tid + NTHR * i, r = q >> 3, c = (q & 7) ^ ((r >> 1) & 7);
     __builtin_amdgcn_global_load_lds((const unsigned*)(G + (size_t)(row0 + r) * ld + k0 + c * 8), (LAS3 unsigned*)(lds + q * 16), 16, 0, 0);
   }
 }
-
 struct TD { const u16* A; const u16* B; int lda, ldb, k0, nk, m0, n0; };
 DI void stage_td(const TD& d, int kt, char* stage_base, int tid) {
   stage_tile_dma(d.A, d.lda, d.m0, d.k0 + kt * 64, stage_base, tid);
-  stage_tile_dma(d.B, d.ldb, d.n0, d.k0 + kt * 64, stage_base + 16384, tid);
-}
-DI void gemm_stream(const TD& cur, bool has_next, const TD& nxt, char* smem, int& buf, f32x16 (&acc)[2][2]) {
-  const int tid = get_tid(), lane = tid & 63, wave = tid >> 6, wm = wave >> 1, wn = wave & 1, l32 = lane & 31, hh = lane >> 5;
-#pragma unroll
-  for (int bi = 0; bi < 2; ++bi)
+  stage_tile_dma(d.B, d.ldb, d.n0, d.k0 + kt * 64, stage_base + 32768, tid);
+}
+DI void gemm_stream(const TD& cur, bool has_next, const TD& nxt, char* smem, int& buf, f32x16 (&acc)[4][2]) {
+  const int tid = get_tid(), lane = tid & 63, wave = tid >> 6, wm = wave >> 2, wn = wave & 3, l32 = lane & 31, hh = lane >> 5;
+#pragma unroll
+  for (int bi = 0; bi < 4; ++bi)
 #pragma unroll
     for (int bj = 0; bj < 2; ++bj)
 #pragma unroll
       for (int r = 0; r < 16; ++r) acc[bi][bj][r] = 0.f;
   const int swz = (l32 >> 1) & 7;
-  const int arow = (wm * 64 + l32) * 128, brow = (wn * 64 + l32) * 128;
+  const int arow = (wm * 128 + l32) * 128, brow = (wn * 64 + l32) * 128;
   const int c0 = ((0 + hh) ^ swz) * 16, c1 = ((2 + hh) ^ swz) * 16, c2 = ((4 + hh) ^ swz) * 16, c3 = ((6 + hh) ^ swz) * 16;
   asm volatile("s_waitcnt vmcnt(0)" ::: "memory");
   __syncthreads();
   const int nk = cur.nk;
   for (int kt = 0; kt < nk; ++kt) {
-    if (kt + 1 < nk) stage_td(cur, kt + 1, smem + (buf ^ 1) * 32768, tid);
-    else if (has_next) stage_td(nxt, 0, smem + (buf ^ 1) * 32768, tid);
-    const char* as = smem + buf * 32768 + arow;
-    const char* bs = smem + buf * 32768 + 16384 + brow;
-    bf16x8 fa0[2], fa1[2], fb0[2], fb1[2];
-    fa0[0] = *(const bf16x8*)(as + c0); fa1[0] = *(const bf16x8*)(as + 4096 + c0);
-    fb0[0] = *(const bf16x8*)(bs + c0); fb1[0] = *(const bf16x8*)(bs + 4096 + c0);
+    if (kt + 1 < nk) stage_td(cur, kt + 1, smem + (buf ^ 1) * 65536, tid);
+    else if (has_next) stage_td(nxt, 0, smem + (buf ^ 1) * 65536, tid);
+    const char* as = smem + buf * 65536 + arow;
+    const char* bs = smem + buf * 65536 + 32768 + brow;
+    bf16x8 fa[2][4], fb[2][2];
+#pragma unroll
+    for (int bi = 0; bi < 4; ++bi) fa[0][bi] = *(const bf16x8*)(as + bi * 4096 + c0);
+#pragma unroll
+    for (int bj = 0; bj < 2; ++bj) fb[0][bj] = *(const bf16x8*)(bs + bj * 4096 + c0);
 #pragma unroll
     for (int ks = 0; ks < 4; ++ks) {
       const int cb = ks & 1, nb = cb ^ 1;
       if (ks < 3) {
         const int co = (ks == 0) ? c1 : (ks == 1) ? c2 : c3;
-        fa0[nb] = *(const bf16x8*)(as + co); fa1[nb] = *(const bf16x8*)(as + 4096 + co);
-        fb0[nb] = *(const bf16x8*)(bs + co); fb1[nb] = *(const bf16x8*)(bs + 4096 + co);
+#pragma unroll
+        for (int bi = 0; bi < 4; ++bi) fa[nb][bi] = *(const bf16x8*)(as + bi * 4096 + co);
+#pragma unroll
+        for (int bj = 0; bj < 2; ++bj) fb[nb][bj] = *(const bf16x8*)(bs + bj * 4096 + co);
       }
       __builtin_amdgcn_s_setprio(1);
-      acc[0][0] = MFMA32(fa0[cb], fb0[cb], acc[0][0]);
-      acc[0][1] = MFMA32(fa0[cb], fb1[cb], acc[0][1]);
-      acc[1][0] = MFMA32(fa1[cb], fb0[cb], acc[1][0]);
-      acc[1][1] = MFMA32(fa1[cb], fb1[cb], acc[1][1]);
+#pragma unroll
+      for (int bi = 0; bi < 4; ++bi)
+#pragma unroll
+        for (int bj = 0; bj < 2; ++bj) acc[bi][bj] = MFMA32(fa[cb][bi], fb[cb][bj], acc[bi][bj]);
       __builtin_amdgcn_s_setprio(0);
     }
     buf ^= 1;
@@ -500,7 +396,7 @@
 }
 
 #define EPI_IDX                                                                                        \
-  const int tid = get_tid(), lane = tid & 63, wave = tid >> 6, wm = wave >> 1, wn = wave & 1, l32 = lane & 31, hh = lane >> 5; \
+  const int tid = get_tid(), lane = tid & 63, wave = tid >> 6, wm = wave >> 2, wn = wave & 3, l32 = lane & 31, hh = lane >> 5; \
   (void)tid; (void)lane; (void)wave; (void)wm; (void)wn; (void)l32; (void)hh;
 DI int crow(int r, int hh) { return (r & 3) + 8 * (r >> 2) + 4 * hh; }
 
@@ -509,10 +405,9 @@
   const u16* A = (const u16*)(p.ws + OFF_H);
   const u16* Bt = (const u16*)(p.ws + OFF_WIN) + (size_t)layer * 1920 * 1024;
   float* proj = (float*)(p.ws + OFF_PROJ);
-  constexpr int MT = NT / 128, NTL = NP / 128;
+  constexpr int MT = NT / 256, NTL = 8, MPX = MT / 8;
   const int xcd_ = blockIdx.x & 7, xj_ = blockIdx.x >> 3, xn_ = gridDim.x >> 3;
-  constexpr int MPX = MT / 8;
-  auto tile_at = [&](int u) { TD d; d.A = A; d.B = Bt; d.lda = 1024; d.ldb = 1024; d.k0 = 0; d.nk = 16; d.m0 = (xcd_ * MPX + u % MPX) * 128; d.n0 = (u / MPX) * 128; return d; };
+  auto tile_at = [&](int u) { TD d; d.A = A; d.B = Bt; d.lda = 1024; d.ldb = 1024; d.k0 = 0; d.nk = 16; d.m0 = (xcd_ * MPX + u % MPX) * 256; d.n0 = (u / MPX) * 256; return d; };
   int buf = 0;
   TD cur = tile_at(xj_ < MPX * NTL ? xj_ : 0);
   if (xj_ < MPX * NTL) stage_td(cur, 0, smem, tid);
@@ -520,21 +415,23 @@
     const bool has_next = (u + xn_ < MPX * NTL);
     const TD nxt = tile_at(has_next ? u + xn_ : u);
     const int m0 = cur.m0, n0 = cur.n0;
-    f32x16 acc[2][2];
+    f32x16 acc[4][2];
     gemm_stream(cur, has_next, nxt, smem, buf, acc);
     cur = nxt;
     const bool lat = m0 >= NCTX;
     const int b_all = lat ? 32 + ((m0 - NCTX) >> 10) : (m0 >> 8);
     const int nkk = lat ? 1536 : 256;
 #pragma unroll
-    for (int bi = 0; bi < 2; ++bi)
+    for (int bi = 0; bi < 4; ++bi)
 #pragma unroll
       for (int bj = 0; bj < 2; ++bj) {
-        const int rb = m0 + wm * 64 + bi * 32;
+        const int rb = m0 + wm * 128 + bi * 32;
         const int cb = n0 + wn * 64 + bj * 32;
         const int col = cb + l32;
-#pragma unroll
-        for (int r = 0; r < 16; ++r) proj[(size_t)(rb + crow(r, hh)) * NP + col] = acc[bi][bj][r];
+        if (cb < NP) {
+#pragma unroll
+          for (int r = 0; r < 16; ++r) proj[(size_t)(rb + crow(r, hh)) * NP + col] = acc[bi][bj][r];
+        }
         const bool isdv = (cb >= 512 && cb < 768), isgv = (cb >= 1152 && cb < 1280);
         if (isdv || isgv) {
           u16* vt; int f;
@@ -555,12 +452,12 @@
 
 DI void phase_g2(const P& p, int layer, char* smem) {
   EPI_IDX
-  constexpr int T_MQ = (NT / 128) * 3, T_MKV = (NKR / 128) * 4, T_GLU = (NT / 128) * 4;
+  constexpr int T_MQ = (NT / 256) * 2, T_MKV = (NKR / 256) * 2;
   const f32x2* tab32 = (const f32x2*)(p.ws + OFF_ROPE);
   auto tile_at = [&](int t) {
     TD d; d.k0 = 0;
-    if (t < T_MQ) { d.A = (const u16*)(p.ws + OFF_CQN); d.B = (const u16*)(p.ws + OFF_WUQ) + (size_t)layer * 384 * 192; d.lda = 192; d.ldb = 192; d.nk = 3; d.m0 = (t / 3) * 128; d.n0 = (t % 3) * 128; }
-    else { const int t2 = t - T_MQ; d.A = (const u16*)(p.ws + OFF_CKVN); d.B = (const u16*)(p.ws + OFF_WUKV) + (size_t)layer * 512 * 128; d.lda = 128; d.ldb = 128; d.nk = 2; d.m0 = (t2 / 4) * 128; d.n0 = (t2 % 4) * 128; }
+    if (t < T_MQ) { d.A = (const u16*)(p.ws + OFF_CQN); d.B = (const u16*)(p.ws + OFF_WUQ) + (size_t)layer * 384 * 192; d.lda = 192; d.ldb = 192; d.nk = 3; d.m0 = (t >> 1) * 256; d.n0 = (t & 1) * 256; }
+    else { const int t2 = t - T_MQ; d.A = (const u16*)(p.ws + OFF_CKVN); d.B = (const u16*)(p.ws + OFF_WUKV) + (size_t)layer * 512 * 128; d.lda = 128; d.ldb = 128; d.nk = 2; d.m0 = (t2 >> 1) * 256; d.n0 = (t2 & 1) * 256; }
     return d;
   };
   int buf = 0;
@@ -570,7 +467,7 @@
   for (int t = blockIdx.x; t < T_MQ + T_MKV; t += gridDim.x) {
     const bool has_next = (t + (int)gridDim.x < T_MQ + T_MKV);
     const TD nxt = tile_at(has_next ? t + (int)gridDim.x : t);
-    f32x16 acc[2][2];
+    f32x16 acc[4][2];
     const int m0 = cur.m0, n0 = cur.n0;
     gemm_stream(cur, has_next, nxt, smem, buf, acc);
     cur = nxt;
@@ -579,55 +476,49 @@
       const float scl = 0.10206207261596575f * LOG2E;
       u16* mq = (u16*)(p.ws + OFF_MQ);
 #pragma unroll
-      for (int bi = 0; bi < 2; ++bi)
+      for (int bi = 0; bi < 4; ++bi)
 #pragma unroll
         for (int bj = 0; bj < 2; ++bj) {
-          const int rb = m0 + wm * 64 + bi * 32;
+          const int rb = m0 + wm * 128 + bi * 32;
           const int cb = n0 + wn * 64 + bj * 32;
           const int col = cb + l32;
-          const bool isrope = lat && ((cb % 96) == 64);
-          const int e = l32, w2 = e & 15, fi = w2 & 7;
-          const bool isx2 = w2 >= 8, half = e >= 16;
-          f32x2 csv[16];
-#pragma unroll
-          for (int r = 0; r < 16; ++r) {
-            const int row = rb + crow(r, hh);
-            int tt = (row - NCTX) & 1023;
-            int pos = half ? (tt & 63) : (tt >> 6);
-            f32x2 one = {1.f, 0.f};
-            csv[r] = isrope ? tab32[pos * 16 + fi] : one;
-          }
-#pragma unroll
-          for (int r = 0; r < 16; ++r) {
-            float v = acc[bi][bj][r];
-            const int row = rb + crow(r, hh);
-            if (isrope) {
-              float pv = __shfl_xor(v, 8);
-              v = v * csv[r][0] + (isx2 ? pv : -pv) * csv[r][1];
+          if (cb < 384) {
+            const bool isrope = lat && ((cb % 96) == 64);
+            const int e = l32, w2 = e & 15, fi = w2 & 7;
+            const bool isx2 = w2 >= 8, half = e >= 16;
+#pragma unroll
+            for (int r = 0; r < 16; ++r) {
+              float v = acc[bi][bj][r];
+              const int row = rb + crow(r, hh);
+              if (isrope) {
+                const int tt = (row - NCTX) & 1023;
+                const int pos = half ? (tt & 63) : (tt >> 6);
+                const f32x2 cs = tab32[pos * 16 + fi];
+                float pv = __shfl_xor(v, 8);
+                v = v * cs[0] + (isx2 ? pv : -pv) * cs[1];
+              }
+              mq[(size_t)row * 384 + col] = f2bf(v * scl);
             }
-            mq[(size_t)row * 384 + col] = f2bf(v * scl);
           }
         }
     } else {
-      const int nt = n0 >> 7;
       const bool lat = m0 >= NCTX;
       const int b_all = lat ? 32 + (m0 - NCTX) / 1536 : (m0 >> 8);
       const int nkk = lat ? 1536 : 256;
       const int kbase = lat ? (m0 - NCTX) % 1536 : (m0 & 255);
-      const int head = nt;
       u16* mk = (u16*)(p.ws + OFF_MKB);
-      u16* mvt = (u16*)(p.ws + OFF_MVT) + vt_off(b_all, head, 4);
-#pragma unroll
-      for (int bi = 0; bi < 2; ++bi)
+#pragma unroll
+      for (int bi = 0; bi < 4; ++bi)
 #pragma unroll
         for (int bj = 0; bj < 2; ++bj) {
-          const int rloc = wm * 64 + bi * 32;
-          const int wcol = wn * 64 + bj * 32 + l32;
-          if (wn == 0) {
-#pragma unroll
-            for (int r = 0; r < 16; ++r) mk[(size_t)(m0 + rloc + crow(r, hh)) * 384 + head * 96 + wcol] = f2bf(acc[bi][bj][r]);
+          const int rloc = wm * 128 + bi * 32;
+          const int cb = n0 + wn * 64 + bj * 32;
+          const int head = cb >> 7, wc = (cb & 127) + l32;
+          if ((cb & 127) < 64) {
+#pragma unroll
+            for (int r = 0; r < 16; ++r) mk[(size_t)(m0 + rloc + crow(r, hh)) * 384 + head * 96 + wc] = f2bf(acc[bi][bj][r]);
           } else {
-            u16* vt = mvt + (size_t)(wcol - 64) * nkk + kbase + rloc;
+            u16* vt = (u16*)(p.ws + OFF_MVT) + vt_off(b_all, head, 4) + (size_t)(wc - 64) * nkk + kbase + rloc;
 #pragma unroll
             for (int j = 0; j < 4; ++j) {
               f32x4 v = {acc[bi][bj][4 * j], acc[bi][bj][4 * j + 1], acc[bi][bj][4 * j + 2], acc[bi][bj][4 * j + 3]};
@@ -637,23 +528,16 @@
         }
     }
   }
-  __syncthreads();
-  for (int t2 = (int)gridDim.x - 1 - (int)blockIdx.x; t2 < T_GLU; t2 += gridDim.x) {
-    {
-      f32x16 acc[2][2];
-      const int mt = t2 / 4, nt = t2 % 4, m0 = mt * 128, n0 = nt * 128;
-      gemm_core<1>(p, layer, nullptr, 0, (const u16*)(p.ws + OFF_WGLU) + (size_t)layer * 512 * 256, 256, m0, n0, smem, acc);
-      u16* mixed = (u16*)(p.ws + OFF_MIXED);
-      const int q = (n0 + wn * 64) >> 6;
-#pragma unroll
-      for (int bi = 0; bi < 2; ++bi) {
-        const int rb = m0 + wm * 64 + bi * 32;
-#pragma unroll
-        for (int r = 0; r < 16; ++r) {
-          float z = acc[bi][0][r], g = acc[bi][1][r];
-          mixed[(size_t)(rb + crow(r, hh)) * 1024 + 512 + q * 32 + l32] = f2bf(z * fsigmoid(g));
-        }
-      }
+  {
+    const int gw = blockIdx.x * NWV + wave, nw = gridDim.x * NWV;
+    const f32x4 dd = *(const f32x4*)(p.in[I_SSMD] + layer * 256 + lane * 4);
+    for (int row = gw; row < NT; row += nw) {
+      const float* y0 = (const float*)(p.ws + OFF_YBUF) + (size_t)row * 256 + lane * 4;
+      float* prow = (float*)(p.ws + OFF_PROJ) + (size_t)row * NP;
+      f32x4 a = *(const f32x4*)y0, b = *(const f32x4*)(y0 + (size_t)NT * 256), c = *(const f32x4*)(prow + 1280 + lane * 4);
+      f32x4 sv = a + b + c * dd;
+      f32x4 g = {gelu_tanh(sv[0]), gelu_tanh(sv[1]), gelu_tanh(sv[2]), gelu_tanh(sv[3])};
+      *(u32x2*)((u16*)prow + lane * 4) = pack4(g);
     }
   }
 }
@@ -663,13 +547,12 @@
   const u16* A = is_out ? (const u16*)(p.ws + OFF_MIXED) : (const u16*)(p.ws + OFF_A);
   const int K = is_out ? 1024 : 4096;
   const u16* Bt = is_out ? (const u16*)(p.ws + OFF_WOUT) + (size_t)layer * 1024 * 1024 : (const u16*)(p.ws + OFF_W2) + (size_t)layer * 1024 * 4096;
-  constexpr int MT = NT / 128, NTL = 8, MPX = MT / 8, NU = MPX * NTL;
+  constexpr int MT = NT / 256, NTL = 4, MPX = MT / 8, NU = MPX * NTL;
   const int xcd_ = blockIdx.x & 7, xj_ = blockIdx.x >> 3, xn_ = gridDim.x >> 3;
   auto tile_at = [&](int u) {
     TD d; d.A = A; d.B = Bt; d.lda = K; d.ldb = K; d.nk = K / 64; d.k0 = 0;
-    const int v = u;
-    d.n0 = (is_out ? v / MPX : v % NTL) * 128;
-    d.m0 = (xcd_ * MPX + (is_out ? v % MPX : v / NTL)) * 128;
+    d.n0 = (u % NTL) * 256;
+    d.m0 = (xcd_ * MPX + u / NTL) * 256;
     return d;
   };
   int buf = 0;
@@ -679,15 +562,15 @@
     const bool has_next = (u + xn_ < NU);
     const TD nxt = tile_at(has_next ? u + xn_ : u);
     const int m0 = cur.m0, n0 = cur.n0;
-    f32x16 acc[2][2];
+    f32x16 acc[4][2];
     gemm_stream(cur, has_next, nxt, smem, buf, acc);
     cur = nxt;
     const float* gate = (const float*)(p.ws + OFF_MOD) + ((size_t)layer * 5 + mod_index(m0)) * 6144 + (is_out ? 2048 : 5120);
 #pragma unroll
-    for (int bi = 0; bi < 2; ++bi)
+    for (int bi = 0; bi < 4; ++bi)
 #pragma unroll
       for (int bj = 0; bj < 2; ++bj) {
-        const int rb = m0 + wm * 64 + bi * 32;
+        const int rb = m0 + wm * 128 + bi * 32;
         const int col = n0 + wn * 64 + bj * 32 + l32;
         const float g = gate[col];
         float rv[16];
@@ -704,10 +587,9 @@
   const u16* A = (const u16*)(p.ws + OFF_H);
   const u16* Bt = (const u16*)(p.ws + OFF_W1) + (size_t)layer * 4096 * 1024;
   u16* a = (u16*)(p.ws + OFF_A);
-  constexpr int MT = NT / 128, NTL = 32;
+  constexpr int MT = NT / 256, NTL = 16, MPX = MT / 8;
   const int xcd_ = blockIdx.x & 7, xj_ = blockIdx.x >> 3, xn_ = gridDim.x >> 3;
-  constexpr int MPX = MT / 8;
-  auto tile_at = [&](int u) { TD d; d.A = A; d.B = Bt; d.lda = 1024; d.ldb = 1024; d.k0 = 0; d.nk = 16; d.m0 = (xcd_ * MPX + u % MPX) * 128; d.n0 = (u / MPX) * 128; return d; };
+  auto tile_at = [&](int u) { TD d; d.A = A; d.B = Bt; d.lda = 1024; d.ldb = 1024; d.k0 = 0; d.nk = 16; d.m0 = (xcd_ * MPX + u % MPX) * 256; d.n0 = (u / MPX) * 256; return d; };
   int buf = 0;
   TD cur = tile_at(xj_ < MPX * NTL ? xj_ : 0);
   if (xj_ < MPX * NTL) stage_td(cur, 0, smem, tid);
@@ -715,14 +597,14 @@
     const bool has_next = (u + xn_ < MPX * NTL);
     const TD nxt = tile_at(has_next ? u + xn_ : u);
     const int m0 = cur.m0, n0 = cur.n0;
-    f32x16 acc[2][2];
+    f32x16 acc[4][2];
     gemm_stream(cur, has_next, nxt, smem, buf, acc);
     cur = nxt;
 #pragma unroll
-    for (int bi = 0; bi < 2; ++bi)
+    for (int bi = 0; bi < 4; ++bi)
 #pragma unroll
       for (int bj = 0; bj < 2; ++bj) {
-        const int rb = m0 + wm * 64 + bi * 32;
+        const int rb = m0 + wm * 128 + bi * 32;
         const int col = n0 + wn * 64 + bj * 32 + l32;
 #pragma unroll
         for (int r = 0; r < 16; ++r) {
@@ -989,7 +871,7 @@
   const int tid_ = get_tid();
   const int lane = tid_ & 63, wave = tid_ >> 6;
   float* lds = (float*)smem + wave * (32 * 132);
-  const int gw = blockIdx.x * 4 + wave, nw = gridDim.x * 4;
+  const int gw = blockIdx.x * NWV + wave, nw = gridDim.x * NWV;
   constexpr int N_SSM = 1152, N_ROWS = NT + 2048;
   for (int item = gw; item < N_SSM; item += nw) ssm_item(p, layer, item, lds, lane);
   const int rw0 = (nw > 256) ? 128 : 0;
@@ -1004,7 +886,7 @@
 template <int KW, int DK>
 DI void attn_block(const u16* __restrict__ Kg, int ldk, const u16* __restrict__ Vt, int nk, const bf16x8 (&qf)[DK / 16], int kcol, char* smem,
                    int tid, f32x16 (&o)[2], float& lsum) {
-  constexpr int KST = KW + 8, KS = DK / 16, KCH = KW / 8, NKC = 64 * KCH / 256;
+  constexpr int KST = KW + 8, KS = DK / 16, KCH = KW / 8, KTOT = 64 * KCH, NKC = (KTOT + NTHR - 1) / NTHR;
   const int lane = tid & 63, l32 = lane & 31, hh = lane >> 5;
   u16* Ks = (u16*)smem;
   u16* Vs = Ks + 2 * 64 * KST;
@@ -1014,16 +896,14 @@
   for (int db = 0; db < 2; ++db)
 #pragma unroll
     for (int r = 0; r < 16; ++r) o[db][r] = 0.f;
-  u32x4 rk[NKC], rv[2];
+  u32x4 rk[NKC], rv[1];
   const int nt = nk / 64;
 #pragma unroll
-  for (int i = 0; i < NKC; ++i) { int c = tid + 256 * i, r = c / KCH, kc = (c % KCH) * 8; rk[i] = *(const u32x4*)(Kg + (size_t)r * ldk + kc); }
-#pragma unroll
-  for (int i = 0; i < 2; ++i) { int c = tid + 256 * i, r = c >> 3, kc = (c & 7) * 8; rv[i] = *(const u32x4*)(Vt + (size_t)r * nk + kc); }
-#pragma unroll
-  for (int i = 0; i < NKC; ++i) { int c = tid + 256 * i, r = c / KCH, kc = (c % KCH) * 8; *(u32x4*)(Ks + r * KST + kc) = rk[i]; }
-#pragma unroll
-  for (int i = 0; i < 2; ++i) { int c = tid + 256 * i, r = c >> 3, kc = (c & 7) * 8; *(u32x4*)(Vs + r * 72 + kc) = rv[i]; }
+  for (int i = 0; i < NKC; ++i) { int c = tid + NTHR * i, r = c / KCH, kc = (c % KCH) * 8; if (c < KTOT) rk[i] = *(const u32x4*)(Kg + (size_t)r * ldk + kc); }
+  { int r = tid >> 3, kc = (tid & 7) * 8; rv[0] = *(const u32x4*)(Vt + (size_t)r * nk + kc); }
+#pragma unroll
+  for (int i = 0; i < NKC; ++i) { int c = tid + NTHR * i, r = c / KCH, kc = (c % KCH) * 8; if (c < KTOT) *(u32x4*)(Ks + r * KST + kc) = rk[i]; }
+  { int r = tid >> 3, kc = (tid & 7) * 8; *(u32x4*)(Vs + r * 72 + kc) = rv[0]; }
   __syncthreads();
   for (int t = 0; t < nt; ++t) {
     const int buf = t & 1;
@@ -1031,9 +911,8 @@
     if (more) {
       const int kt = (t + 1) * 64;
 #pragma unroll
-      for (int i = 0; i < NKC; ++i) { int c = tid + 256 * i, r = c / KCH, kc = (c % KCH) * 8; rk[i] = *(const u32x4*)(Kg + (size_t)(kt + r) * ldk + kc); }
-#pragma unroll
-      for (int i = 0; i < 2; ++i) { int c = tid + 256 * i, r = c >> 3, kc = (c & 7) * 8; rv[i] = *(const u32x4*)(Vt + (size_t)r * nk + kt + kc); }
+      for (int i = 0; i < NKC; ++i) { int c = tid + NTHR * i, r = c / KCH, kc = (c % KCH) * 8; if (c < KTOT) rk[i] = *(const u32x4*)(Kg + (size_t)(kt + r) * ldk + kc); }
+      { int r = tid >> 3, kc = (tid & 7) * 8; rv[0] = *(const u32x4*)(Vt + (size_t)r * nk + kt + kc); }
     }
     const u16* ks = Ks + buf * 64 * KST + l32 * KST + kcol + hh * 8;
     const u16* vs = Vs + buf * 64 * 72 + l32 * 72 + hh * 8;
@@ -1078,13 +957,13 @@
       bf16x8 v1 = *(const bf16x8*)(vs + 32 * 72 + s2 * 16);
       o[0] = MFMA32(v0, pf, o[0]);
       o[1] = MFMA32(v1, pf, o[1]);
+      if (s2 == 1) __builtin_amdgcn_sched_barrier(0);
     }
     if (more) {
       const int nb = buf ^ 1;
 #pragma unroll
-      for (int i = 0; i < NKC; ++i) { int c = tid + 256 * i, r = c / KCH, kc = (c % KCH) * 8; *(u32x4*)(Ks + nb * 64 * KST + r * KST + kc) = rk[i]; }
-#pragma unroll
-      for (int i = 0; i < 2; ++i) { int c = tid + 256 * i, r = c >> 3, kc = (c & 7) * 8; *(u32x4*)(Vs + nb * 64 * 72 + r * 72 + kc) = rv[i]; }
+      for (int i = 0; i < NKC; ++i) { int c = tid + NTHR * i, r = c / KCH, kc = (c % KCH) * 8; if (c < KTOT) *(u32x4*)(Ks + nb * 64 * KST + r * KST + kc) = rk[i]; }
+      { int r = tid >> 3, kc = (tid & 7) * 8; *(u32x4*)(Vs + nb * 64 * 72 + r * 72 + kc) = rv[0]; }
     }
     __syncthreads();
   }
@@ -1105,15 +984,15 @@
 DI void attn_item(const P& p, int layer, int item, char* smem, int tid) {
   const int lane = tid & 63, wave = tid >> 6, l32 = lane & 31, hh = lane >> 5;
   bool lat; int kind, b, hd, qblk;
-  if (item < 512) {
+  if (item < 256) {
     lat = true;
-    if (item < 256) { kind = 0; b = item >> 6; hd = (item >> 4) & 3; qblk = item & 15; }
-    else { int it = item - 256; kind = 1 + (it >> 7); it &= 127; b = it >> 5; hd = (it >> 3) & 3; qblk = it & 7; }
+    if (item < 128) { kind = 0; b = item >> 5; hd = (item >> 3) & 3; qblk = item & 7; }
+    else { int it = item - 128; kind = 1 + (it >> 6); it &= 63; b = it >> 4; hd = (it >> 2) & 3; qblk = it & 3; }
   } else {
     lat = false;
-    int it = item - 512;
-    if (it < 512) { kind = 0; b = it >> 4; hd = (it >> 2) & 3; qblk = it & 3; }
-    else { it -= 512; kind = 1 + (it >> 8); it &= 255; b = it >> 3; hd = (it >> 1) & 3; qblk = it & 1; }
+    int it = item - 256;
+    if (it < 256) { kind = 0; b = it >> 3; hd = (it >> 1) & 3; qblk = it & 1; }
+    else { it -= 256; kind = 1 + (it >> 7); it &= 127; b = it >> 2; hd = it & 3; qblk = 0; }
   }
   const int nk = lat ? 1536 : 256;
   const int b_all = lat ? 32 + b : b;
@@ -1122,7 +1001,7 @@
   f32x16 o[2]; float ls;
   if (kind == 0) {
     const int ns = wave & 1, qb = wave >> 1;
-    const int q0 = tok0 + qblk * 64 + qb * 32;
+    const int q0 = tok0 + qblk * 128 + qb * 32;
     const u16* Q = (const u16*)(p.ws + OFF_DQ) + (size_t)(q0 + l32) * 256 + hd * 64 + ns * 32 + hh * 8;
     bf16x8 qf[2];
     qf[0] = *(const bf16x8*)Q; qf[1] = *(const bf16x8*)(Q + 16);
@@ -1131,7 +1010,8 @@
     float d1 = 0.f, d2 = 0.f;
     if (lane < 32) { d1 = p.in[I_LQ1][layer * 32 + lane] * p.in[I_LK1][layer * 32 + lane]; d2 = p.in[I_LQ2][layer * 32 + lane] * p.in[I_LK2][layer * 32 + lane]; }
     d1 = wave_sum(d1); d2 = wave_sum(d2);
-    const float lam_init = layer == 0 ? 0.2f : (0.8f - 0.6f * 0.7408182206817179f);
+    int ly_ = layer; asm volatile("" : "+s"(ly_));
+    const float lam_init = ly_ == 0 ? 0.2f : (0.8f - 0.6f * 0.7408182206817179f);
     const float lam = expf(d1) - expf(d2) + lam_init;
     float* cmb = (float*)smem + qb * (64 * 33);
     if (ns == 1) {
@@ -1164,7 +1044,7 @@
     }
     __syncthreads();
   } else if (kind == 1) {
-    const int q0 = tok0 + qblk * 128 + wave * 32;
+    const int q0 = tok0 + qblk * 256 + wave * 32;
     const u16* Q = (const u16*)(p.ws + OFF_GQ) + (size_t)(q0 + l32) * 256 + hd * 64 + hh * 8;
     bf16x8 qf[4];
 #pragma unroll
@@ -1173,7 +1053,7 @@
                        smem, tid, o, ls);
     store_o((u16*)(p.ws + OFF_MIXED) + (size_t)(q0 + l32) * 1024 + 256 + hd * 64, o, 1.f / ls, hh);
   } else {
-    const int q0 = tok0 + qblk * 128 + wave * 32;
+    const int q0 = tok0 + qblk * 256 + wave * 32;
     const u16* Q = (const u16*)(p.ws + OFF_MQ) + (size_t)(q0 + l32) * 384 + hd * 96 + hh * 8;
     bf16x8 qf[6];
 #pragma unroll
@@ -1185,24 +1065,51 @@
 }
 
 DI void phase_at(const P& p, int layer, char* smem) {
-  const int tid = get_tid();
-  constexpr int N_ITEMS = 1536;
-  if (gridDim.x == 512) {
+  EPI_IDX
+  constexpr int N_ITEMS = 768;
+  if (gridDim.x == 256) {
     const int b = blockIdx.x;
     attn_item(p, layer, b, smem, tid);
     __syncthreads();
-    if (b < 256) {
+    if (b < 128) {
+      attn_item(p, layer, 256 + b, smem, tid); __syncthreads();
       attn_item(p, layer, 512 + b, smem, tid); __syncthreads();
-      attn_item(p, layer, 1024 + b, smem, tid); __syncthreads();
-      attn_item(p, layer, 1280 + b, smem, tid); __syncthreads();
-    } else if (b < 384) {
-      attn_item(p, layer, 512 + 256 + 2 * (b - 256), smem, tid); __syncthreads();
-      attn_item(p, layer, 512 + 256 + 2 * (b - 256) + 1, smem, tid); __syncthreads();
+      attn_item(p, layer, 640 + b, smem, tid); __syncthreads();
+    } else if (b < 192) {
+      attn_item(p, layer, 256 + 128 + 2 * (b - 128), smem, tid); __syncthreads();
+      attn_item(p, layer, 256 + 128 + 2 * (b - 128) + 1, smem, tid); __syncthreads();
     }
   } else {
     for (int item = blockIdx.x; item < N_ITEMS; item += gridDim.x) {
       attn_item(p, layer, item, smem, tid);
       __syncthreads();
+    }
+  }
+  {
+    constexpr int T_GLU = (NT / 256) * 2;
+    auto tile_at = [&](int t) { TD d; d.A = (const u16*)(p.ws + OFF_PROJ); d.lda = NP * 2; d.B = (const u16*)(p.ws + OFF_WGLU) + (size_t)layer * 512 * 256; d.ldb = 256; d.k0 = 0; d.nk = 4; d.m0 = (t >> 1) * 256; d.n0 = (t & 1) * 256; return d; };
+    int buf = 0;
+    const int t0 = (int)gridDim.x - 1 - (int)blockIdx.x;
+    TD cur = tile_at(t0 < T_GLU ? t0 : 0);
+    if (t0 < T_GLU) stage_td(cur, 0, smem, tid);
+    for (int t = t0; t < T_GLU; t += gridDim.x) {
+      const bool has_next = (t + (int)gridDim.x < T_GLU);
+      const TD nxt = tile_at(has_next ? t + (int)gridDim.x : t);
+      const int m0 = cur.m0, n0 = cur.n0;
+      f32x16 acc[4][2];
+      gemm_stream(cur, has_next, nxt, smem, buf, acc);
+      cur = nxt;
+      u16* mixed = (u16*)(p.ws + OFF_MIXED);
+      const int q = (n0 + wn * 64) >> 6;
+#pragma unroll
+      for (int bi = 0; bi < 4; ++bi) {
+        const int rb = m0 + wm * 128 + bi * 32;
+#pragma unroll
+        for (int r = 0; r < 16; ++r) {
+          float z = acc[bi][0][r], g = acc[bi][1][r];
+          mixed[(size_t)(rb + crow(r, hh)) * 1024 + 512 + q * 32 + l32] = f2bf(z * fsigmoid(g));
+        }
+      }
     }
   }
 }
@@ -1269,7 +1176,9 @@
   __syncthreads();
 }
 
-DI void run_phase(const P& p, int ph, int layer, char* smem) {
+DI void run_phase(const P& p_, int ph, int layer, char* smem) {
+  P p = p_;
+  asm volatile("" : "+s"(p.ws), "+s"(p.out));
   switch (ph) {
     case 0: prologue(p, smem); break;
     case 1: norm_phase(p, layer, 0); break;
@@ -1287,7 +1196,7 @@
 
 extern __shared__ __attribute__((aligned(16))) char dyn_smem[];
 
-__global__ void __launch_bounds__(256, 2) fwd_mega(P p) {
+__global__ void __launch_bounds__(512) fwd_mega(P p) {
   if (p.ws == nullptr) { cg::grid_group grid = cg::this_grid(); grid.sync(); }
   volatile LAS unsigned* st = (volatile LAS unsigned*)(dyn_smem + LDS_BYTES);
   if (threadIdx.x == 0) { st[0] = 0u; st[1] = 0u; st[2] = 0u; st[3] = 0u; }
@@ -1305,7 +1214,7 @@
 }
 
 #if !MEGA
-__global__ void __launch_bounds__(256, 2) fwd_phase(P p, int ph, int layer) { run_phase(p, ph, layer, dyn_smem); }
+__global__ void __launch_bounds__(512) fwd_phase(P p, int ph, int layer) { run_phase(p, ph, layer, dyn_smem); }
 #endif
 
 extern "C" void kernel_launch(void* const* d_in, const int* in_sizes, int n_in, void* d_out, int out_size, void* d_ws, size_t ws_size,
@@ -1319,9 +1228,9 @@
 #if !MEGA
     (void)hipFuncSetAttribute((const void*)fwd_phase, hipFuncAttributeMaxDynamicSharedMemorySize, LDS_BYTES);
 #endif
-    (void)hipOccupancyMaxActiveBlocksPerMultiprocessor(&per_cu, (const void*)fwd_mega, 256, LDS_BYTES + 16);
+    (void)hipOccupancyMaxActiveBlocksPerMultiprocessor(&per_cu, (const void*)fwd_mega, NTHR, LDS_BYTES + 16);
     if (per_cu < 1) per_cu = 1;
-    if (per_cu > 2) per_cu = 2;
+    if (per_cu > 1) per_cu = 1;
     grid_blocks = cus * per_cu;
     if (ws_size < WS_NEED) fprintf(stderr, "kernel_launch: workspace too small: %zu < %zu\n", ws_size, (size_t)WS_NEED);
   }
@@ -1332,12 +1241,12 @@
 #if MEGA
   (void)hipMemsetAsync((char*)d_ws + OFF_BAR, 0, XCD_BAR_WORDS * 4, stream);
   void* args[] = {&p};
-  hipError_t e = hipLaunchCooperativeKernel((const void*)fwd_mega, dim3(grid_blocks), dim3(256), args, LDS_BYTES + 16, stream);
+  hipError_t e = hipLaunchCooperativeKernel((const void*)fwd_mega, dim3(grid_blocks), dim3(NTHR), args, LDS_BYTES + 16, stream);
   if (e != hipSuccess) fprintf(stderr, "cooperative launch failed: %s (grid %d)\n", hipGetErrorString(e), grid_blocks);
 #else
-  hipLaunchKernelGGL(fwd_phase, dim3(grid_blocks), dim3(256), LDS_BYTES, stream, p, 0, 0);
+  hipLaunchKernelGGL(fwd_phase, dim3(grid_blocks), dim3(NTHR), LDS_BYTES, stream, p, 0, 0);
   for (int l = 0; l < 2; ++l)
-    for (int ph = 1; ph <= 9; ++ph) hipLaunchKernelGGL(fwd_phase, dim3(grid_blocks), dim3(256), LDS_BYTES, stream, p, ph, l);
-  hipLaunchKernelGGL(fwd_phase, dim3(grid_blocks), dim3(256), LDS_BYTES, stream, p, 10, 0);
+    for (int ph = 1; ph <= 9; ++ph) hipLaunchKernelGGL(fwd_phase, dim3(grid_blocks), dim3(NTHR), LDS_BYTES, stream, p, ph, l);
+  hipLaunchKernelGGL(fwd_phase, dim3(grid_blocks), dim3(NTHR), LDS_BYTES, stream, p, 10, 0);
 #endif
 }
```

New measurement: 1.382 ms. About the same (-1.0%).
